# Performance work log

Hardware: AMD Instinct MI355X
Metric: run time of the kernel (lower is better)

The kernel has to match this reference:

```python
"""One inference step (prompt group + sample group) of a 2-layer hybrid post-norm decoder trunk.

Per layer (DeepNorm post-norm, alpha = (2*DEPTH)**0.25):
  x <- LN_a(alpha*x + 0.5*SwiGLU_a(x))                      (macaron half-step FFN #1)
  x <- LN_m(alpha*x + W_out[ sig(g_A)*PoolBranch + sig(g_B)*GLABranch ])
  x <- LN_b(alpha*x + 0.5*SwiGLU_b(x))                      (macaron half-step FFN #2)
Both token mixers read the same normalised x through ONE combined input projection whose
columns are split into: pool input u | GLA q | GLA k | GLA v | GLA low-rank decay | GLA output
gate r | branch gate A | branch gate B.

Inputs:
  x_prompt  (BATCH, SEQ, D_MODEL)          new sequences, positions 0..SEQ-1
  x_sample  (DEC_BATCH, DEC_SEQ, D_MODEL)  new tokens at positions PAST_LEN..PAST_LEN+DEC_SEQ-1
  state_pool (DEPTH, DEC_BATCH, POOL_BUF, POOL_WIDTH)     last 15 pooling-input rows
  state_gla  (DEPTH, DEC_BATCH, GLA_HEADS, GLA_DK, GLA_DV) GLA recurrent matrix state
  weights (leading DEPTH axis).
Returns the tuple:
  y_prompt        (BATCH, SEQ, D_MODEL)
  y_sample        (DEC_BATCH, DEC_SEQ, D_MODEL)
  new_pool_prompt (DEPTH, BATCH, POOL_BUF, POOL_WIDTH)
  new_gla_prompt  (DEPTH, BATCH, GLA_HEADS, GLA_DK, GLA_DV)
  new_pool_sample (DEPTH, DEC_BATCH, POOL_BUF, POOL_WIDTH)
  new_gla_sample  (DEPTH, DEC_BATCH, GLA_HEADS, GLA_DK, GLA_DV)
"""
import math
import jax, jax.numpy as jnp
from jax import lax
import numpy as np

D_MODEL = 2048
BATCH = 4
SEQ = 2048
DEPTH = 2
DEC_BATCH = 128
DEC_SEQ = 8
PAST_LEN = 16384

POOL_WINDOWS = (2, 4, 8, 16)
POOL_GROUPS = 4
POOL_WIDTH = D_MODEL // 2
POOL_GW = POOL_WIDTH // POOL_GROUPS
POOL_OUT_GW = D_MODEL // POOL_GROUPS
POOL_BUF = max(POOL_WINDOWS) - 1
GLA_HEADS = 4
GLA_DK = D_MODEL // 2 // GLA_HEADS
GLA_DV = D_MODEL // GLA_HEADS
GLA_K = GLA_HEADS * GLA_DK
GLA_V = GLA_HEADS * GLA_DV
GLA_RANK = 16
GLA_TAU = 16.0
GLA_CHUNK = 64
D_FF = 5632
LN_EPS = 1e-5
HEAD_NORM_EPS = 1e-6
ALPHA = (2 * DEPTH) ** 0.25
BETA = (8 * DEPTH) ** -0.25
IN_WIDTH = POOL_WIDTH + 2 * GLA_K + GLA_V + GLA_RANK + GLA_V + 2 * D_MODEL


def _layer_norm(x, g, b):
    xf = x.astype(jnp.float32)
    mu = jnp.mean(xf, axis=-1, keepdims=True)
    xc = xf - mu
    var = jnp.mean(xc * xc, axis=-1, keepdims=True)
    return (xc * lax.rsqrt(var + LN_EPS) * g + b).astype(x.dtype)


def _swiglu(x, w_in, w_out):
    gate, up = jnp.split(x @ w_in, 2, axis=-1)
    return (jax.nn.silu(gate) * up) @ w_out


def _split_proj(h):
    sizes = (POOL_WIDTH, GLA_K, GLA_K, GLA_V, GLA_RANK, GLA_V, D_MODEL, D_MODEL)
    idx = [int(i) for i in np.cumsum(sizes)[:-1]]
    return jnp.split(h, idx, axis=-1)


def _pool_mixer(u, buf, start, pool_w, pool_scale):
    """u (B,T,POOL_WIDTH), buf (B,POOL_BUF,POOL_WIDTH) -> (B,T,D_MODEL), new buf."""
    B, T, P = u.shape
    ext = jnp.concatenate([buf.astype(u.dtype), u], axis=1)
    cs = jnp.cumsum(jnp.concatenate([jnp.zeros((B, 1, P), jnp.float32),
                                     ext.astype(jnp.float32)], axis=1), axis=1)
    off = POOL_BUF + 1
    pos = start + jnp.arange(T)
    outs = []
    for g, w in enumerate(POOL_WINDOWS):
        sl = slice(g * POOL_GW, (g + 1) * POOL_GW)
        win_sum = cs[:, off:off + T, sl] - cs[:, off - w:off - w + T, sl]
        cnt = jnp.minimum(w, pos + 1).astype(jnp.float32)[None, :, None]
        outs.append(win_sum / cnt - u[:, :, sl].astype(jnp.float32))
    pooled = jnp.stack(outs, axis=2).astype(u.dtype)
    y = jnp.einsum('btgc,gcd->btgd', pooled, pool_w).reshape(B, T, D_MODEL) * pool_scale
    return y, ext[:, -POOL_BUF:]


def _gla(q, k, v, loga, S0):
    """Per-token GLA recurrence S_t = diag(a_t) S_{t-1} + k_t^T v_t, o_t = q_t S_t, evaluated in chunks.
    q,k,loga (B,T,H,DK); v (B,T,H,DV); S0 (B,H,DK,DV)."""
    B, T, H, _ = q.shape
    C = math.gcd(T, GLA_CHUNK)
    n = T // C

    def to_chunks(a):
        return a.astype(jnp.float32).reshape(B, n, C, H, a.shape[-1]).transpose(1, 0, 3, 2, 4)

    mask = jnp.tril(jnp.ones((C, C), bool))[None, None, :, :, None]

    def step(S, inp):
        qc, kc, vc, lc = inp
        b = jnp.cumsum(lc, axis=2)
        o_inter = jnp.einsum('bhik,bhkv->bhiv', qc * jnp.exp(b), S)
        diff = b[:, :, :, None, :] - b[:, :, None, :, :]
        decay = jnp.exp(jnp.where(mask, diff, -jnp.inf))
        A = jnp.einsum('bhik,bhjk,bhijk->bhij', qc, kc, decay)
        o = o_inter + jnp.einsum('bhij,bhjv->bhiv', A, vc)
        b_last = b[:, :, -1:, :]
        S_new = jnp.exp(b_last[:, :, 0, :])[..., None] * S + \
            jnp.einsum('bhjk,bhjv->bhkv', kc * jnp.exp(b_last - b), vc)
        return S_new, o

    S_fin, o = lax.scan(step, S0.astype(jnp.float32),
                        (to_chunks(q), to_chunks(k), to_chunks(v), to_chunks(loga)))
    o = o.transpose(1, 0, 3, 2, 4).reshape(B, T, H, v.shape[-1])
    return o, S_fin.astype(S0.dtype)


def _token_mix(x, pool_buf, gla_state, start, w_in, pool_w, pool_scale, a_up, a_bias,
               head_g, w_gla_out, w_out):
    B, T, _ = x.shape
    u, q, k, v, a_lo, r, g_a, g_b = _split_proj(x @ w_in)
    y_a, new_buf = _pool_mixer(u, pool_buf, start, pool_w, pool_scale)
    loga = jax.nn.log_sigmoid((a_lo @ a_up + a_bias).astype(jnp.float32)) / GLA_TAU
    heads = lambda t, d: t.reshape(B, T, GLA_HEADS, d)
    o, new_S = _gla(heads(q, GLA_DK) * GLA_DK ** -0.5, heads(k, GLA_DK), heads(v, GLA_DV),
                    heads(loga, GLA_DK), gla_state)
    o = o * lax.rsqrt(jnp.mean(o * o, axis=-1, keepdims=True) + HEAD_NORM_EPS)
    o = (o.reshape(B, T, GLA_V) * head_g).astype(x.dtype)
    y_b = (o * jax.nn.silu(r)) @ w_gla_out
    merged = jax.nn.sigmoid(g_a) * y_a + jax.nn.sigmoid(g_b) * y_b
    return merged @ w_out, new_buf, new_S


def _trunk(x, pool_bufs, gla_states, start, ln_g, ln_b, w_ffn_in, w_ffn_out, w_in, pool_w,
           pool_scale, a_up, a_bias, head_g, w_gla_out, w_out):
    new_bufs, new_states = [], []
    for l in range(DEPTH):
        x = _layer_norm(ALPHA * x + 0.5 * _swiglu(x, w_ffn_in[l, 0], w_ffn_out[l, 0]),
                        ln_g[l, 0], ln_b[l, 0])
        m, nb, ns = _token_mix(x, pool_bufs[l], gla_states[l], start, w_in[l], pool_w[l],
                               pool_scale[l], a_up[l], a_bias[l], head_g[l], w_gla_out[l], w_out[l])
        x = _layer_norm(ALPHA * x + m, ln_g[l, 1], ln_b[l, 1])
        x = _layer_norm(ALPHA * x + 0.5 * _swiglu(x, w_ffn_in[l, 1], w_ffn_out[l, 1]),
                        ln_g[l, 2], ln_b[l, 2])
        new_bufs.append(nb)
        new_states.append(ns)
    return x, jnp.stack(new_bufs), jnp.stack(new_states)


def setup_inputs(seed: int = 0) -> dict:
    key = jax.random.key(seed)
    ks = jax.random.split(key, 18)
    nrm = lambda k, shape, scale: jax.random.normal(k, shape, jnp.float32) * scale
    return {
        "x_prompt": nrm(ks[0], (BATCH, SEQ, D_MODEL), 1.0),
        "x_sample": nrm(ks[1], (DEC_BATCH, DEC_SEQ, D_MODEL), 1.0),
        "state_pool": nrm(ks[2], (DEPTH, DEC_BATCH, POOL_BUF, POOL_WIDTH), 1.0),
        "state_gla": nrm(ks[3], (DEPTH, DEC_BATCH, GLA_HEADS, GLA_DK, GLA_DV), 0.5),
        "ln_g": 1.0 + nrm(ks[4], (DEPTH, 3, D_MODEL), 0.02),
        "ln_b": nrm(ks[5], (DEPTH, 3, D_MODEL), 0.01),
        "w_ffn_in": nrm(ks[6], (DEPTH, 2, D_MODEL, 2 * D_FF), D_MODEL ** -0.5),
        "w_ffn_out": nrm(ks[7], (DEPTH, 2, D_FF, D_MODEL), BETA * D_FF ** -0.5),
        "w_in": nrm(ks[8], (DEPTH, D_MODEL, IN_WIDTH), D_MODEL ** -0.5),
        "pool_w": nrm(ks[9], (DEPTH, POOL_GROUPS, POOL_GW, POOL_OUT_GW), POOL_GW ** -0.5),
        "pool_scale": 1.0 + nrm(ks[10], (DEPTH, D_MODEL), 0.02),
        "a_up": nrm(ks[11], (DEPTH, GLA_RANK, GLA_K), GLA_RANK ** -0.5),
        "a_bias": nrm(ks[12], (DEPTH, GLA_K), 0.1),
        "head_g": 1.0 + nrm(ks[13], (DEPTH, GLA_V), 0.02),
        "w_gla_out": nrm(ks[14], (DEPTH, GLA_V, D_MODEL), GLA_V ** -0.5),
        "w_out": nrm(ks[15], (DEPTH, D_MODEL, D_MODEL), BETA * D_MODEL ** -0.5),
    }


def reference(x_prompt, x_sample, state_pool, state_gla, ln_g, ln_b, w_ffn_in, w_ffn_out,
              w_in, pool_w, pool_scale, a_up, a_bias, head_g, w_gla_out, w_out):
    B = x_prompt.shape[0]
    zero_pool = jnp.zeros((DEPTH, B, POOL_BUF, POOL_WIDTH), x_prompt.dtype)
    zero_gla = jnp.zeros((DEPTH, B, GLA_HEADS, GLA_DK, GLA_DV), state_gla.dtype)
    y_prompt, new_pool_prompt, new_gla_prompt = _trunk(
        x_prompt, zero_pool, zero_gla, 0, ln_g, ln_b, w_ffn_in, w_ffn_out, w_in, pool_w,
        pool_scale, a_up, a_bias, head_g, w_gla_out, w_out)
    y_sample, new_pool_sample, new_gla_sample = _trunk(
        x_sample, state_pool, state_gla, PAST_LEN, ln_g, ln_b, w_ffn_in, w_ffn_out, w_in, pool_w,
        pool_scale, a_up, a_bias, head_g, w_gla_out, w_out)
    return (y_prompt, y_sample, new_pool_prompt, new_gla_prompt, new_pool_sample, new_gla_sample)
```

## Files before the change

### kernel.hip

```cpp
#include <hip/hip_runtime.h>
#include <cstdio>
#include <cstdint>

#ifndef MK_PER_PHASE
#define MK_PER_PHASE 0
#endif

namespace pg8 {
#define PG8_LAS __attribute__((address_space(3)))
typedef unsigned short bf16_t;
typedef short bf16x8 __attribute__((ext_vector_type(8)));
typedef float f32x4 __attribute__((ext_vector_type(4)));
typedef unsigned u32x4 __attribute__((ext_vector_type(4)));
typedef unsigned u32x2 __attribute__((ext_vector_type(2)));
constexpr int BM = 256, BK = 64, HALF = 128, HTB = HALF * BK * 2  , STAGE_BYTES = 8 * HTB, NXCD = 8, WGM = 8;

__host__ __device__ __forceinline__ int lds_byte(int r, int c) { const int st = (r >> 4) * 2 + (c >> 5), rr = r & 15, cc = c & 31, ob = rr * 64 + cc * 2; return st * 1024 + (ob ^ (((ob >> 9) & 1) << 5)); }
__host__ __device__ __forceinline__ void stage_rc(int b, int& R, int& C) { const int st = b / 1024, sb = b % 1024, swz = sb ^ (((sb >> 9) & 1) << 5); R = (st >> 1) * 16 + swz / 64; C = (st & 1) * 32 + (swz % 64) / 2; }
__host__ __device__ __forceinline__ int perm32(int rho) { const int n = rho >> 4, i = rho & 15; return 8 * (i >> 2) + 4 * n + (i & 3); }

struct Unit { int pm, pn; };
struct Gemm { const bf16_t* A; const bf16_t* Bt; int M, N, K, lda, ldb, a_shift, a_mul; };

struct StaticOrder {
    int nM, nN, nwg, G, c;
    __host__ __device__ void init(int M, int N, int G_, int c_) { nM = M / BM; nN = N / BM; nwg = nM * nN; G = G_; c = c_; }
    __host__ __device__ bool next(int i, Unit& u) const {
        const long L = (long)i * G + c; if (L >= nwg) return false;
        int wgid = (int)L; { const int q = nwg / NXCD, r = nwg % NXCD, xcd = wgid % NXCD, off = wgid / NXCD; wgid = (xcd < r ? xcd * (q + 1) : r * (q + 1) + (xcd - r) * q) + off; }
        const int nig = WGM * nN, gid = wgid / nig, fm = gid * WGM, gsz = (nM - fm) < WGM ? (nM - fm) : WGM;
        u.pm = fm + ((wgid % nig) % gsz); u.pn = (wgid % nig) / gsz; return true;
    }
    __device__ __forceinline__ void a_ready(const Unit&) const {}
    __device__ __forceinline__ void done(const Unit&) const {}
};

__device__ __forceinline__ unsigned cvt_pk_bf16(float lo, float hi) { unsigned r; asm volatile("v_cvt_pk_bf16_f32 %0, %1, %2" : "=v"(r) : "v"(lo), "v"(hi)); return r; }
__device__ __forceinline__ float bf_lo(unsigned w) { return __uint_as_float(w << 16); }
__device__ __forceinline__ float bf_hi(unsigned w) { return __uint_as_float(w & 0xffff0000u); }
__device__ __forceinline__ float sigmoidf_(float x) { return __builtin_amdgcn_rcpf(1.0f + __expf(-x)); }
__device__ __forceinline__ float siluf_(float x) { return x * sigmoidf_(x); }


struct EpiBf16 {
    static constexpr bool PERM = true;
    bf16_t* O; int ldc;
    __device__ __forceinline__ void operator()(const f32x4 (&acc)[2][2][4][2], const Unit& u, int wr, int wc, int fr, int fq) const {
        const int row0 = u.pm * BM + wr * 64 + fr, col0 = u.pn * BM + wc * 32 + 8 * fq;
#pragma unroll
        for (int ai = 0; ai < 2; ++ai)
#pragma unroll
            for (int m = 0; m < 4; ++m) { bf16_t* rowp = O + (size_t)(row0 + ai * HALF + m * 16) * ldc + col0;
#pragma unroll
                for (int bj = 0; bj < 2; ++bj) { const f32x4 v0 = acc[ai][bj][m][0], v1 = acc[ai][bj][m][1];
                    u32x4 w; w.x = cvt_pk_bf16(v0[0], v0[1]); w.y = cvt_pk_bf16(v0[2], v0[3]); w.z = cvt_pk_bf16(v1[0], v1[1]); w.w = cvt_pk_bf16(v1[2], v1[3]);
                    *(u32x4*)(rowp + bj * HALF) = w; } }
    }
};
struct EpiSwiGLU {
    static constexpr bool PERM = true;
    bf16_t* O; int ldc;
    __device__ __forceinline__ void operator()(const f32x4 (&acc)[2][2][4][2], const Unit& u, int wr, int wc, int fr, int fq) const {
        const int row0 = u.pm * BM + wr * 64 + fr, col0 = u.pn * HALF + wc * 32 + 8 * fq;
#pragma unroll
        for (int ai = 0; ai < 2; ++ai)
#pragma unroll
            for (int m = 0; m < 4; ++m) { bf16_t* rowp = O + (size_t)(row0 + ai * HALF + m * 16) * ldc + col0;
                float o[8];
#pragma unroll
                for (int n = 0; n < 2; ++n)
#pragma unroll
                    for (int e = 0; e < 4; ++e) o[4 * n + e] = siluf_(acc[ai][0][m][n][e]) * acc[ai][1][m][n][e];
                u32x4 w; w.x = cvt_pk_bf16(o[0], o[1]); w.y = cvt_pk_bf16(o[2], o[3]); w.z = cvt_pk_bf16(o[4], o[5]); w.w = cvt_pk_bf16(o[6], o[7]);
                *(u32x4*)rowp = w; }
    }
};
struct EpiResid {
    static constexpr bool PERM = false;
    float* Y; const float* resA; const float* resB; int split; float alpha, s;
    __device__ __forceinline__ void operator()(const f32x4 (&acc)[2][2][4][2], const Unit& u, int wr, int wc, int fr, int fq) const {
        const int row0 = u.pm * BM + wr * 64 + fr, col0 = u.pn * BM + wc * 32 + 4 * fq;
        const float* rbase = (u.pm * BM < split) ? resA + (size_t)row0 * 2048 : resB + (size_t)(row0 - split) * 2048;
#pragma unroll
        for (int ai = 0; ai < 2; ++ai)
#pragma unroll
            for (int m = 0; m < 4; ++m) { const size_t ro = (size_t)(ai * HALF + m * 16) * 2048 + col0; float* yp = Y + (size_t)row0 * 2048 + ro; const float* rp = rbase + ro;
#pragma unroll
                for (int bj = 0; bj < 2; ++bj)
#pragma unroll
                    for (int n = 0; n < 2; ++n) { const f32x4 r = *(const f32x4*)(rp + bj * HALF + n * 16); *(f32x4*)(yp + bj * HALF + n * 16) = r * alpha + acc[ai][bj][m][n] * s; }
                asm volatile("" ::: "memory"); }
    }
};
struct EpiUqka {
    static constexpr bool PERM = true;
    bf16_t* HQ; float* ALO;
    __device__ __forceinline__ void operator()(const f32x4 (&acc)[2][2][4][2], const Unit& u, int wr, int wc, int fr, int fq) const {
        const int row0 = u.pm * BM + wr * 64 + fr;
        if (u.pn < 12) {
            const float sc = (u.pn >= 4 && u.pn < 8) ? 0.0625f : 1.0f; const int col0 = u.pn * BM + wc * 32 + 8 * fq;
#pragma unroll
            for (int ai = 0; ai < 2; ++ai)
#pragma unroll
                for (int m = 0; m < 4; ++m) { bf16_t* rowp = HQ + (size_t)(row0 + ai * HALF + m * 16) * 3072 + col0;
#pragma unroll
                    for (int bj = 0; bj < 2; ++bj) { const f32x4 v0 = acc[ai][bj][m][0] * sc, v1 = acc[ai][bj][m][1] * sc;
                        u32x4 w; w.x = cvt_pk_bf16(v0[0], v0[1]); w.y = cvt_pk_bf16(v0[2], v0[3]); w.z = cvt_pk_bf16(v1[0], v1[1]); w.w = cvt_pk_bf16(v1[2], v1[3]);
                        *(u32x4*)(rowp + bj * HALF) = w; } }
        } else if (wc == 0 && fq < 2) {
#pragma unroll
            for (int ai = 0; ai < 2; ++ai)
#pragma unroll
                for (int m = 0; m < 4; ++m) { float* rowp = ALO + (size_t)(row0 + ai * HALF + m * 16) * 16 + 8 * fq;
                    *(f32x4*)rowp = acc[ai][0][m][0]; *(f32x4*)(rowp + 4) = acc[ai][0][m][1]; }
        }
    }
};
struct EpiRgg {
    static constexpr bool PERM = true;
    bf16_t* HR;
    __device__ __forceinline__ void operator()(const f32x4 (&acc)[2][2][4][2], const Unit& u, int wr, int wc, int fr, int fq) const {
        const int row0 = u.pm * BM + wr * 64 + fr, col0 = u.pn * BM + wc * 32 + 8 * fq; const bool is_r = u.pn < 8;
#pragma unroll
        for (int ai = 0; ai < 2; ++ai)
#pragma unroll
            for (int m = 0; m < 4; ++m) { bf16_t* rowp = HR + (size_t)(row0 + ai * HALF + m * 16) * 6144 + col0;
#pragma unroll
                for (int bj = 0; bj < 2; ++bj) { float o[8];
#pragma unroll
                    for (int n = 0; n < 2; ++n)
#pragma unroll
                        for (int e = 0; e < 4; ++e) { const float x = acc[ai][bj][m][n][e], sg = sigmoidf_(x); o[4 * n + e] = is_r ? x * sg : sg; }
                    u32x4 w; w.x = cvt_pk_bf16(o[0], o[1]); w.y = cvt_pk_bf16(o[2], o[3]); w.z = cvt_pk_bf16(o[4], o[5]); w.w = cvt_pk_bf16(o[6], o[7]);
                    *(u32x4*)(rowp + bj * HALF) = w; } }
    }
};
struct EpiPool {
    static constexpr bool PERM = true;
    bf16_t* YA; const bf16_t* HR; const float* ps;
    __device__ __forceinline__ void operator()(const f32x4 (&acc)[2][2][4][2], const Unit& u, int wr, int wc, int fr, int fq) const {
        const int row0 = u.pm * BM + wr * 64 + fr, col0 = u.pn * BM + wc * 32 + 8 * fq;
#pragma unroll
        for (int bj = 0; bj < 2; ++bj) { const f32x4 pv0 = *(const f32x4*)(ps + col0 + bj * HALF), pv1 = *(const f32x4*)(ps + col0 + bj * HALF + 4);
#pragma unroll
        for (int ai = 0; ai < 2; ++ai)
#pragma unroll
            for (int m = 0; m < 4; ++m) { const size_t r = (size_t)(row0 + ai * HALF + m * 16);
                { const u32x4 g = *(const u32x4*)(HR + r * 6144 + 2048 + col0 + bj * HALF);
                    const f32x4 v0 = acc[ai][bj][m][0] * pv0, v1 = acc[ai][bj][m][1] * pv1;
                    u32x4 w; w.x = cvt_pk_bf16(v0[0] * bf_lo(g.x), v0[1] * bf_hi(g.x)); w.y = cvt_pk_bf16(v0[2] * bf_lo(g.y), v0[3] * bf_hi(g.y));
                    w.z = cvt_pk_bf16(v1[0] * bf_lo(g.z), v1[1] * bf_hi(g.z)); w.w = cvt_pk_bf16(v1[2] * bf_lo(g.w), v1[3] * bf_hi(g.w));
                    *(u32x4*)(YA + r * 2048 + col0 + bj * HALF) = w; }
                if (m & 1) asm volatile("" ::: "memory"); } }
    }
};
struct EpiMerge {
    static constexpr bool PERM = true;
    bf16_t* MG; const bf16_t* YA; const bf16_t* HR;
    __device__ __forceinline__ void operator()(const f32x4 (&acc)[2][2][4][2], const Unit& u, int wr, int wc, int fr, int fq) const {
        const int row0 = u.pm * BM + wr * 64 + fr, col0 = u.pn * BM + wc * 32 + 8 * fq;
#pragma unroll
        for (int ai = 0; ai < 2; ++ai)
#pragma unroll
            for (int m = 0; m < 4; ++m) { const size_t r = (size_t)(row0 + ai * HALF + m * 16);
#pragma unroll
                for (int bj = 0; bj < 2; ++bj) { const u32x4 g = *(const u32x4*)(HR + r * 6144 + 4096 + col0 + bj * HALF); const u32x4 y = *(const u32x4*)(YA + r * 2048 + col0 + bj * HALF);
                    const f32x4 v0 = acc[ai][bj][m][0], v1 = acc[ai][bj][m][1];
                    u32x4 w; w.x = cvt_pk_bf16(bf_lo(y.x) + v0[0] * bf_lo(g.x), bf_hi(y.x) + v0[1] * bf_hi(g.x)); w.y = cvt_pk_bf16(bf_lo(y.y) + v0[2] * bf_lo(g.y), bf_hi(y.y) + v0[3] * bf_hi(g.y));
                    w.z = cvt_pk_bf16(bf_lo(y.z) + v1[0] * bf_lo(g.z), bf_hi(y.z) + v1[1] * bf_hi(g.z)); w.w = cvt_pk_bf16(bf_lo(y.w) + v1[2] * bf_lo(g.w), bf_hi(y.w) + v1[3] * bf_hi(g.w));
                    *(u32x4*)(MG + r * 2048 + col0 + bj * HALF) = w; }
                asm volatile("" ::: "memory"); }
    }
};

template <class Epi, class Sched, bool ALIGN_EPI = true, bool SP2 = true>
__device__ __forceinline__ void gemm_phase(PG8_LAS unsigned char* lds, const Gemm g, const Sched& S, const Epi& E) {
    int tid_ = threadIdx.x; asm volatile("" : "+v"(tid_));
    const int tid = tid_, wid = __builtin_amdgcn_readfirstlane(tid >> 6), lane = tid & 63, wr = wid >> 2, wc = wid & 3, fr = lane & 15, fq = lane >> 4;
    const int K = g.K, nt = K / BK;
    unsigned voffA[2], voffB[2];
#pragma unroll
    for (int i = 0; i < 2; ++i) { int R, C; stage_rc(tid * 16 + i * 8192, R, C); const int Rb = Epi::PERM ? ((R & ~31) + perm32(R & 31)) : R;
        voffA[i] = (unsigned)(R * g.lda + C) * 2u; voffB[i] = (unsigned)(Rb * g.ldb + C) * 2u; }
    const size_t kstep = (size_t)(BK * 2);
    const size_t hstepA = (size_t)HALF * g.lda * 2, hstepB = (size_t)HALF * g.ldb * 2;
    const size_t tstepA = 2 * hstepA, tstepB = 2 * hstepB;
    const unsigned ldsw = (unsigned)wid * 1024u;
    const int aoff = lds_byte(wr * 64 + fr, fq * 8), boff = lds_byte(wc * 32 + fr, fq * 8);
#define PG8_SA(b, h) (((b) * 2 + (h)) * HTB)
#define PG8_SB(b, h) ((4 + (b) * 2 + (h)) * HTB)
#define PG8_STAGE(bufoff, gbase, voff) do { _Pragma("unroll") for (int _i = 0; _i < 2; ++_i) \
        __builtin_amdgcn_global_load_lds((const unsigned*)((const char*)(gbase) + (voff)[_i]), (PG8_LAS unsigned*)(lds + (bufoff) + ldsw + _i * 8192), 16, 0, 0); } while (0)
#define PG8_LDA(dst, b, h) do { _Pragma("unroll") for (int m = 0; m < 4; ++m) _Pragma("unroll") for (int k = 0; k < 2; ++k) dst[m][k] = *(const PG8_LAS bf16x8*)(lds + PG8_SA(b, h) + aoff + m * 2048 + k * 1024); } while (0)
#define PG8_LDB(dst, b, h) do { _Pragma("unroll") for (int n = 0; n < 2; ++n) _Pragma("unroll") for (int k = 0; k < 2; ++k) dst[n][k] = *(const PG8_LAS bf16x8*)(lds + PG8_SB(b, h) + boff + n * 2048 + k * 1024); } while (0)
#define PG8_MMA(ai, bj, At, Bt) do { __builtin_amdgcn_s_setprio(1); _Pragma("unroll") for (int m = 0; m < 4; ++m) _Pragma("unroll") for (int n = 0; n < 2; ++n) _Pragma("unroll") for (int k = 0; k < 2; ++k) \
        acc[ai][bj][m][n] = __builtin_amdgcn_mfma_f32_16x16x32_bf16(Bt[n][k], At[m][k], acc[ai][bj][m][n], 0, 0, 0); __builtin_amdgcn_s_setprio(0); } while (0)
#define PG8_WAIT_V(n) asm volatile("s_waitcnt vmcnt(" #n ")" ::: "memory")
#define PG8_WAIT_L(n) asm volatile("s_waitcnt lgkmcnt(" #n ")" ::: "memory")
#define PG8_BAR __builtin_amdgcn_s_barrier()
#define PG8_SCHED __builtin_amdgcn_sched_barrier(0)
#define PG8_APTR(u) ((const char*)g.A + (size_t)(u).pm * tstepA + (size_t)(((u).pn >> g.a_shift) * g.a_mul) * 2)
#define PG8_BPTR(u) ((const char*)g.Bt + (size_t)(u).pn * tstepB)
    Unit cur, nxt; int ui = 0;
    if (!S.next(0, cur)) return;
    f32x4 acc[2][2][4][2];
#pragma unroll
    for (int a = 0; a < 2; ++a)
#pragma unroll
        for (int b = 0; b < 2; ++b)
#pragma unroll
            for (int m = 0; m < 4; ++m)
#pragma unroll
                for (int n = 0; n < 2; ++n) acc[a][b][m][n] = (f32x4){0.f, 0.f, 0.f, 0.f};
    bf16x8 At[4][2], B0[2][2], B1[2][2];
    const char* cA = PG8_APTR(cur); const char* cB = PG8_BPTR(cur);
    S.a_ready(cur);
    if constexpr (SP2) {
        PG8_STAGE(PG8_SB(0, 0), cB, voffB); PG8_STAGE(PG8_SB(0, 1), cB + hstepB, voffB); PG8_STAGE(PG8_SA(0, 0), cA, voffA); PG8_STAGE(PG8_SA(0, 1), cA + hstepA, voffA);
        if (wr == 1) PG8_BAR;
        PG8_WAIT_V(2); PG8_BAR;
        PG8_STAGE(PG8_SB(1, 0), cB + kstep, voffB); PG8_STAGE(PG8_SA(1, 0), cA + kstep, voffA); PG8_STAGE(PG8_SB(1, 1), cB + hstepB + kstep, voffB);
        PG8_WAIT_V(6); PG8_BAR;
    } else {
        PG8_STAGE(PG8_SB(0, 0), cB, voffB); PG8_STAGE(PG8_SA(0, 0), cA, voffA); PG8_STAGE(PG8_SB(0, 1), cB + hstepB, voffB); PG8_STAGE(PG8_SA(0, 1), cA + hstepA, voffA);
        if (wr == 1) PG8_BAR;
        PG8_WAIT_V(4); PG8_BAR;
        PG8_STAGE(PG8_SB(1, 0), cB + kstep, voffB); PG8_STAGE(PG8_SA(1, 0), cA + kstep, voffA); PG8_STAGE(PG8_SB(1, 1), cB + hstepB + kstep, voffB);
        PG8_WAIT_V(6); PG8_BAR;
    }
    for (;;) {
        const bool has_next = S.next(ui + 1, nxt);
        const char* nA = has_next ? PG8_APTR(nxt) : cA; const char* nB = has_next ? PG8_BPTR(nxt) : cB;
        for (int t = 0; t < nt; t += 2) {
            const bool last = (t == nt - 2);
            const char* a1 = cA + (size_t)(t + 1) * kstep;
            const char* a2 = last ? nA : cA + (size_t)(t + 2) * kstep; const char* b2 = last ? nB : cB + (size_t)(t + 2) * kstep;
            const char* a3 = a2 + kstep; const char* b3 = b2 + kstep;
            if (last && has_next) S.a_ready(nxt);
            if constexpr (SP2) {
            PG8_LDB(B0, 0, 0); PG8_LDB(B1, 0, 1); PG8_SCHED; PG8_LDA(At, 0, 0); PG8_STAGE(PG8_SA(1, 1), a1 + hstepA, voffA);
            PG8_WAIT_V(8); PG8_WAIT_L(0); PG8_BAR; PG8_MMA(0, 0, At, B0); PG8_MMA(0, 1, At, B1); PG8_BAR; PG8_SCHED;
            PG8_LDA(At, 0, 1); PG8_STAGE(PG8_SB(0, 0), b2, voffB); PG8_STAGE(PG8_SB(0, 1), b2 + hstepB, voffB); PG8_STAGE(PG8_SA(0, 0), a2, voffA);
            PG8_WAIT_V(8); PG8_WAIT_L(0); PG8_BAR; PG8_MMA(1, 0, At, B0); PG8_MMA(1, 1, At, B1); PG8_BAR; PG8_SCHED;
            PG8_LDB(B0, 1, 0); PG8_LDB(B1, 1, 1); PG8_SCHED; PG8_LDA(At, 1, 0); PG8_STAGE(PG8_SA(0, 1), a2 + hstepA, voffA);
            PG8_WAIT_V(8); PG8_WAIT_L(0); PG8_BAR; PG8_MMA(0, 0, At, B0); PG8_MMA(0, 1, At, B1); PG8_BAR; PG8_SCHED;
            PG8_LDA(At, 1, 1); PG8_STAGE(PG8_SB(1, 0), b3, voffB); PG8_STAGE(PG8_SB(1, 1), b3 + hstepB, voffB); PG8_STAGE(PG8_SA(1, 0), a3, voffA);
            PG8_WAIT_V(8); PG8_WAIT_L(0); PG8_BAR; PG8_MMA(1, 0, At, B0); PG8_MMA(1, 1, At, B1); PG8_BAR; PG8_SCHED;
            } else {
            PG8_LDB(B0, 0, 0); PG8_SCHED; PG8_LDA(At, 0, 0); PG8_STAGE(PG8_SA(1, 1), a1 + hstepA, voffA);
            PG8_WAIT_L(8); PG8_BAR; PG8_WAIT_L(0); PG8_MMA(0, 0, At, B0); PG8_BAR; PG8_SCHED;
            PG8_LDB(B1, 0, 1); PG8_STAGE(PG8_SB(0, 0), b2, voffB);
            PG8_BAR; PG8_WAIT_L(0); PG8_MMA(0, 1, At, B1); PG8_BAR;
            PG8_LDA(At, 0, 1); PG8_STAGE(PG8_SA(0, 0), a2, voffA);
            PG8_BAR; PG8_WAIT_L(0); PG8_MMA(1, 0, At, B0); PG8_BAR; PG8_SCHED;
            PG8_STAGE(PG8_SB(0, 1), b2 + hstepB, voffB);
            PG8_WAIT_V(6); PG8_BAR; PG8_MMA(1, 1, At, B1); PG8_BAR;
            PG8_LDB(B0, 1, 0); PG8_SCHED; PG8_LDA(At, 1, 0); PG8_STAGE(PG8_SA(0, 1), a2 + hstepA, voffA);
            PG8_WAIT_L(8); PG8_BAR; PG8_WAIT_L(0); PG8_MMA(0, 0, At, B0); PG8_BAR; PG8_SCHED;
            PG8_LDB(B1, 1, 1); PG8_STAGE(PG8_SB(1, 0), b3, voffB);
            PG8_BAR; PG8_WAIT_L(0); PG8_MMA(0, 1, At, B1); PG8_BAR;
            PG8_LDA(At, 1, 1); PG8_STAGE(PG8_SA(1, 0), a3, voffA);
            PG8_BAR; PG8_WAIT_L(0); PG8_MMA(1, 0, At, B0); PG8_BAR; PG8_SCHED;
            PG8_STAGE(PG8_SB(1, 1), b3 + hstepB, voffB);
            PG8_WAIT_V(6); PG8_BAR; PG8_MMA(1, 1, At, B1); PG8_BAR;
            }
        }
        if constexpr (ALIGN_EPI) { if (wr == 0) PG8_BAR; }
        E(acc, cur, wr, wc, fr, fq); S.done(cur);
        if (!has_next) break;
#pragma unroll
        for (int a = 0; a < 2; ++a)
#pragma unroll
            for (int b = 0; b < 2; ++b)
#pragma unroll
                for (int m = 0; m < 4; ++m)
#pragma unroll
                    for (int n = 0; n < 2; ++n) acc[a][b][m][n] = (f32x4){0.f, 0.f, 0.f, 0.f};
        cur = nxt; cA = nA; cB = nB; ++ui;
        if constexpr (ALIGN_EPI) { if (wr == 1) PG8_BAR; }
    }
    PG8_WAIT_V(0);
    if constexpr (!ALIGN_EPI) { if (wr == 0) PG8_BAR; }
    PG8_BAR;
#undef PG8_SA
#undef PG8_SB
#undef PG8_STAGE
#undef PG8_LDA
#undef PG8_LDB
#undef PG8_MMA
#undef PG8_WAIT_V
#undef PG8_WAIT_L
#undef PG8_BAR
#undef PG8_SCHED
#undef PG8_APTR
#undef PG8_BPTR
}
}

constexpr int NWAVES = 8;
constexpr int D = 2048, MP = 8192, MS = 1024, M = MP + MS;
constexpr int SEQ = 2048, NB = 4, DECB = 128, DECT = 8;
constexpr int FF = 5632, FF2 = 2 * FF, INW = 11280;
constexpr int PW = 1024, PBUF = 15;
constexpr int GH = 4, DK = 256, DV = 512, GK = 1024, GV = 2048, RANK = 16;
constexpr float LN_EPS = 1e-5f, HN_EPS = 1e-6f;
constexpr float ALPHA = 1.41421356237309515f;
constexpr int NCHUNK = 256;

constexpr size_t O_Y = 0, O_NPP = (size_t)M * D, O_NGP = O_NPP + (size_t)2 * NB * PBUF * PW, O_NPS = O_NGP + (size_t)2 * NB * GH * DK * DV,
                 O_NGS = O_NPS + (size_t)2 * DECB * PBUF * PW, O_END = O_NGS + (size_t)2 * DECB * GH * DK * DV;

constexpr size_t MiB = 1u << 20;
constexpr size_t WS_CTL = 0, CTL_ZERO_BYTES = 1 * MiB;
constexpr size_t SZ_WFI = (size_t)FF2 * D * 2, SZ_WFO = (size_t)D * FF * 2, SZ_WUQKA = (size_t)3328 * D * 2, SZ_WV = (size_t)D * D * 2, SZ_WRGG = (size_t)6144 * D * 2,
                 SZ_WPOOL = (size_t)2048 * 256 * 2, SZ_WSQ = (size_t)D * D * 2;
constexpr size_t WS_WFI = 1 * MiB;
constexpr size_t WS_WFO = WS_WFI + 4 * SZ_WFI;
constexpr size_t WS_WUQKA = WS_WFO + 4 * SZ_WFO;
constexpr size_t WS_WV = WS_WUQKA + 2 * SZ_WUQKA;
constexpr size_t WS_WRGG = WS_WV + 2 * SZ_WV;
constexpr size_t WS_WPOOL = WS_WRGG + 2 * SZ_WRGG;
constexpr size_t WS_WGO = WS_WPOOL + 2 * SZ_WPOOL;
constexpr size_t WS_WO = WS_WGO + 2 * SZ_WSQ;
constexpr size_t WS_XF = WS_WO + 2 * SZ_WSQ;
constexpr size_t WS_XB = WS_XF + (size_t)M * D * 4;
constexpr size_t WS_Y = WS_XB + (size_t)M * D * 2;
constexpr size_t WS_ACT = WS_Y + (size_t)M * D * 4;
constexpr size_t WS_HQ = WS_ACT + (size_t)M * FF * 2;
constexpr size_t WS_HR = WS_HQ + (size_t)M * 3072 * 2;
constexpr size_t WS_VT = WS_HR + (size_t)M * 6144 * 2;
constexpr size_t WS_ALO = WS_VT + (size_t)M * D * 2;
constexpr size_t WS_POOLED = WS_ALO + 1 * MiB;
constexpr size_t WS_QT = WS_POOLED + (size_t)M * 1024 * 2;
constexpr size_t WS_KT = WS_QT + (size_t)M * 1024 * 2;
constexpr size_t WS_KHT = WS_KT + (size_t)M * 1024 * 2;
constexpr size_t WS_GDEC = WS_KHT + (size_t)M * 1024 * 2;
constexpr size_t WS_ORAW = WS_GDEC + 1 * MiB;
constexpr size_t WS_OG = WS_ORAW + (size_t)M * D * 4;
constexpr size_t WS_YA = WS_OG + (size_t)M * D * 2;
constexpr size_t WS_MG = WS_YA + (size_t)M * D * 2;
constexpr size_t WS_END = WS_MG + (size_t)M * D * 2;
constexpr int CW_BAR = 4096;
constexpr int CW_QUEUE = 16384;

constexpr int RING_BYTES = 135168;
constexpr int LDSCTL_OFF = RING_BYTES, MISC_OFF = LDSCTL_OFF + 320;
constexpr int LDS_BYTES = 147456;

#define GAS __attribute__((address_space(1)))
#define LAS __attribute__((address_space(3)))
typedef unsigned short bf16;
typedef unsigned v4u __attribute__((ext_vector_type(4)));
typedef unsigned v2u __attribute__((ext_vector_type(2)));
typedef float f32x4 __attribute__((ext_vector_type(4)));
typedef float f32x2 __attribute__((ext_vector_type(2)));
typedef short bf16x8 __attribute__((ext_vector_type(8)));
typedef short bf16x4 __attribute__((ext_vector_type(4)));
typedef GAS unsigned gu32;
#define RLX_AGENT __ATOMIC_RELAXED, __HIP_MEMORY_SCOPE_AGENT
#define LDS_WAIT() asm volatile("s_waitcnt lgkmcnt(0)" ::: "memory")
#define VM_WAIT() asm volatile("s_waitcnt vmcnt(0)" ::: "memory")
__device__ __forceinline__ unsigned f2bf(float f) { unsigned u = __builtin_bit_cast(unsigned, f); return (u + 0x7fffu + ((u >> 16) & 1u)) >> 16; }
__device__ __forceinline__ unsigned pk2(float lo, float hi) { return pg8::cvt_pk_bf16(lo, hi); }
__device__ __forceinline__ float bf2f(bf16 b) { return __uint_as_float(((unsigned)b) << 16); }

#define XB_TMO      128
#define XB_XCNT(j)  (256  + 64 * (j))
#define XB_XSUB(j)  (1280 + 64 * (j))
#define XB_XGEN(j)  (2304 + 64 * (j))
#define XB_TOP      3328
#define XB_TOPGEN   3392
#define XCD_BAR_WORDS 3456
#define XB_SPIN_CAP (1u << 20)

__device__ __forceinline__ unsigned xb_ld(unsigned* p)              { return __hip_atomic_load(p, __ATOMIC_RELAXED, __HIP_MEMORY_SCOPE_AGENT); }
__device__ __forceinline__ unsigned xb_add(unsigned* p, unsigned v) { return __hip_atomic_fetch_add(p, v, __ATOMIC_RELAXED, __HIP_MEMORY_SCOPE_AGENT); }
__device__ __forceinline__ unsigned xb_xcc_id() { return (unsigned)__builtin_amdgcn_s_getreg((3 << 11) | 20) & 0xFu; }
#define XB_SPIN(cond, bar) do { unsigned _sp = 0; while (cond) { __builtin_amdgcn_s_sleep(1); \
    if ((++_sp & 255u) == 0u) { if (xb_ld(&(bar)[XB_TMO])) break; if (_sp > XB_SPIN_CAP) { atomicAdd(&(bar)[XB_TMO], 1u); break; } } } } while (0)

struct XcdBarrier { unsigned* bar; unsigned x; volatile LAS unsigned* st; };

__device__ __forceinline__ XcdBarrier xcd_barrier_post(unsigned* bar, volatile LAS unsigned* st) {
    XcdBarrier b; b.bar = bar; b.x = xb_xcc_id(); b.st = st;
    if (threadIdx.x == 0) (void)xb_add(&bar[XB_XCNT(b.x)], 1u);
    return b;
}
__device__ __forceinline__ void xcd_barrier_complete(unsigned* bar, unsigned x, unsigned& nloc, unsigned& nx) {
    const unsigned G = gridDim.x * gridDim.y * gridDim.z;
    unsigned sum, cnt, mine, sp = 0u;
    for (;;) {
        sum = 0u; cnt = 0u; mine = 0u;
#pragma unroll
        for (unsigned j = 0; j < 16; ++j) { const unsigned c = xb_ld(&bar[XB_XCNT(j)]); sum += c; cnt += (c > 0u) ? 1u : 0u; mine = (j == x) ? c : mine; }
        if (sum == G) break;
        __builtin_amdgcn_s_sleep(1);
        if ((++sp & 255u) == 0u) { if (xb_ld(&bar[XB_TMO])) break; if (sp > XB_SPIN_CAP) { atomicAdd(&bar[XB_TMO], 1u); break; } }
    }
    nloc = mine > 0u ? mine : 1u; nx = cnt > 0u ? cnt : 1u;
}
__device__ __forceinline__ void xcd_barrier(const XcdBarrier& b) {
    asm volatile("s_waitcnt vmcnt(0)" ::: "memory");
    __syncthreads();
    if (threadIdx.x == 0) {
        unsigned* bar = b.bar;
        __builtin_amdgcn_s_waitcnt(0);
        unsigned nloc = b.st[0], nx = b.st[1];
        if (nloc == 0u) { xcd_barrier_complete(bar, b.x, nloc, nx); b.st[0] = nloc; b.st[1] = nx; }
        const unsigned old = xb_add(&bar[XB_XSUB(b.x)], 1u);
        const unsigned gen = old / nloc;
        if (old + 1u == (gen + 1u) * nloc) {
            __builtin_amdgcn_fence(__ATOMIC_RELEASE, "agent");
            asm volatile("s_waitcnt vmcnt(0)" ::: "memory");
            const unsigned og = xb_add(&bar[XB_TOP], 1u);
            const unsigned tg = og / nx;
            if (og + 1u == (tg + 1u) * nx) xb_add(&bar[XB_TOPGEN], 1u);
            else XB_SPIN(xb_ld(&bar[XB_TOPGEN]) == tg, bar);
            __builtin_amdgcn_fence(__ATOMIC_ACQUIRE, "agent");
            xb_add(&bar[XB_XGEN(b.x)], 1u);
            asm volatile("s_waitcnt vmcnt(0)" ::: "memory");
        } else {
            XB_SPIN(xb_ld(&bar[XB_XGEN(b.x)]) == gen, bar);
            __builtin_amdgcn_fence(__ATOMIC_ACQUIRE, "agent");
            asm volatile("s_waitcnt vmcnt(0)" ::: "memory");
        }
    }
    __syncthreads();
}

struct Args { const float* in[16]; float* out; unsigned char* ws; int ph_lo, ph_hi; };
extern __shared__ __attribute__((aligned(16))) unsigned char lds_raw[];
constexpr int TAB_OFF = LDSCTL_OFF + 64;
#define LDSB ((LAS unsigned char*)lds_raw)
__device__ __forceinline__ GAS unsigned char* tab_ptr(int i) {
    volatile LAS unsigned* t = (volatile LAS unsigned*)(LDSB + TAB_OFF) + 2 * i;
    const unsigned lo = __builtin_amdgcn_readfirstlane(t[0]), hi = __builtin_amdgcn_readfirstlane(t[1]);
    return (GAS unsigned char*)(((unsigned long long)hi << 32) | lo);
}
#define TP(T, i) ((T*)tab_ptr(i))
#define TID ((int)threadIdx.x)
#define LANE ((int)(threadIdx.x & 63))
#define WAVE (__builtin_amdgcn_readfirstlane((int)(threadIdx.x >> 6)))
#define GRID ((int)gridDim.x)
#define BID ((int)blockIdx.x)
struct Frame {};
__device__ __forceinline__ int opaque_tid() { int t = threadIdx.x; asm volatile("" : "+v"(t)); return t; }
#define PHASE_IDS const int tid_o = opaque_tid(), lane_o = tid_o & 63, wave_o = __builtin_amdgcn_readfirstlane(tid_o >> 6)
__device__ __forceinline__ float wave_sum(float v) {
#pragma unroll
    for (int o = 1; o < 64; o <<= 1) v += __shfl_xor(v, o);
    return v;
}

__device__ __forceinline__ void transpose_item(const float* W, int ldw, int k0, int n0, bf16* WT, int ldd, int dst_row0, LAS float* scr, int lane) {
#pragma unroll 8
    for (int i = 0; i < 32; ++i) { const int kk = 2 * i + (lane >> 5); scr[kk * 33 + (lane & 31)] = W[(size_t)(k0 + kk) * ldw + n0 + (lane & 31)]; }
    LDS_WAIT(); asm volatile("" ::: "memory");
    const int c = lane & 7;
#pragma unroll
    for (int j = 0; j < 4; ++j) { const int n = (lane >> 3) + 8 * j; const LAS float* s = scr + (8 * c) * 33 + n;
        v4u o; o.x = pk2(s[0 * 33], s[1 * 33]); o.y = pk2(s[2 * 33], s[3 * 33]); o.z = pk2(s[4 * 33], s[5 * 33]); o.w = pk2(s[6 * 33], s[7 * 33]);
        *(GAS v4u*)(WT + (size_t)(dst_row0 + n) * ldd + k0 + 8 * c) = o; }
    LDS_WAIT(); asm volatile("" ::: "memory");
}
constexpr int IT_FI = (D / 64) * (FF2 / 32);
constexpr int IT_FO = (FF / 64) * (D / 32);
constexpr int IT_UQK = (D / 64) * (3072 / 32);
constexpr int IT_ALO = (D / 64);
constexpr int IT_V = (D / 64) * (2048 / 32);
constexpr int IT_RGG = (D / 64) * (6144 / 32);
constexpr int IT_POOL = 4 * (256 / 64) * (512 / 32);
constexpr int IT_SQ = (D / 64) * (D / 32);
constexpr int IT_LAYER = 2 * IT_FI + 2 * IT_FO + IT_UQK + IT_ALO + IT_V + IT_RGG + IT_POOL + 2 * IT_SQ;

__device__ __forceinline__ void p0_prologue(Frame& F) {
    PHASE_IDS;
    unsigned char* const ws = TP(unsigned char, 17);
    LAS float* scr = (LAS float*)(LDSB + wave_o * 16384);
    const int gw = BID * NWAVES + wave_o, NGW = GRID * NWAVES;
    const float* w_ffn_in = TP(const float, 6); const float* w_ffn_out = TP(const float, 7); const float* w_in = TP(const float, 8); const float* pool_w = TP(const float, 9);
    const float* w_gla_out = TP(const float, 14); const float* w_out = TP(const float, 15);
    for (int it = gw; it < 2 * IT_LAYER; it += NGW) {
        const int l = it / IT_LAYER; int r = it % IT_LAYER;
        if (r < 2 * IT_FI) { const int f = r / IT_FI; r %= IT_FI; const int nblk = FF2 / 32, kb = r / nblk, nb = r % nblk, n0 = 32 * nb, seg = n0 / FF, c = n0 % FF;
            transpose_item(w_ffn_in + (size_t)(l * 2 + f) * D * FF2, FF2, 64 * kb, n0, (bf16*)(ws + WS_WFI + (size_t)(l * 2 + f) * SZ_WFI), D, 256 * (c / 128) + 128 * seg + (c % 128), scr, lane_o); continue; }
        r -= 2 * IT_FI;
        if (r < 2 * IT_FO) { const int f = r / IT_FO; r %= IT_FO; const int nblk = D / 32, kb = r / nblk, nb = r % nblk;
            transpose_item(w_ffn_out + (size_t)(l * 2 + f) * FF * D, D, 64 * kb, 32 * nb, (bf16*)(ws + WS_WFO + (size_t)(l * 2 + f) * SZ_WFO), FF, 32 * nb, scr, lane_o); continue; }
        r -= 2 * IT_FO;
        const float* wi = w_in + (size_t)l * D * INW;
        if (r < IT_UQK) { const int nblk = 3072 / 32, kb = r / nblk, nb = r % nblk;
            transpose_item(wi, INW, 64 * kb, 32 * nb, (bf16*)(ws + WS_WUQKA + (size_t)l * SZ_WUQKA), D, 32 * nb, scr, lane_o); continue; }
        r -= IT_UQK;
        if (r < IT_ALO) { transpose_item(wi, INW, 64 * r, 5120, (bf16*)(ws + WS_WUQKA + (size_t)l * SZ_WUQKA), D, 3072, scr, lane_o); continue; }
        r -= IT_ALO;
        if (r < IT_V) { const int nblk = 2048 / 32, kb = r / nblk, nb = r % nblk;
            transpose_item(wi, INW, 64 * kb, 3072 + 32 * nb, (bf16*)(ws + WS_WV + (size_t)l * SZ_WV), D, 32 * nb, scr, lane_o); continue; }
        r -= IT_V;
        if (r < IT_RGG) { const int nblk = 6144 / 32, kb = r / nblk, nb = r % nblk;
            transpose_item(wi, INW, 64 * kb, 5136 + 32 * nb, (bf16*)(ws + WS_WRGG + (size_t)l * SZ_WRGG), D, 32 * nb, scr, lane_o); continue; }
        r -= IT_RGG;
        if (r < IT_POOL) { const int g = r / 64, rr = r % 64, kb = rr / 16, nb = rr % 16;
            transpose_item(pool_w + (size_t)(l * 4 + g) * 256 * 512, 512, 64 * kb, 32 * nb, (bf16*)(ws + WS_WPOOL + (size_t)l * SZ_WPOOL), 256, g * 512 + 32 * nb, scr, lane_o); continue; }
        r -= IT_POOL;
        if (r < IT_SQ) { const int nblk = D / 32, kb = r / nblk, nb = r % nblk;
            transpose_item(w_gla_out + (size_t)l * D * D, D, 64 * kb, 32 * nb, (bf16*)(ws + WS_WGO + (size_t)l * SZ_WSQ), D, 32 * nb, scr, lane_o); continue; }
        r -= IT_SQ;
        { const int nblk = D / 32, kb = r / nblk, nb = r % nblk;
            transpose_item(w_out + (size_t)l * D * D, D, 64 * kb, 32 * nb, (bf16*)(ws + WS_WO + (size_t)l * SZ_WSQ), D, 32 * nb, scr, lane_o); }
    }
    for (int l = 0; l < 2; ++l) { GAS v4u* z = (GAS v4u*)(ws + WS_WUQKA + (size_t)l * SZ_WUQKA + (size_t)3104 * D * 2); const int n16 = (3328 - 3104) * D * 2 / 16;
        for (int i = gw * 64 + lane_o; i < n16; i += NGW * 64) z[i] = (v4u){0u, 0u, 0u, 0u}; }
    const float* xp = TP(const float, 0); const float* xs = TP(const float, 1); bf16* XB = (bf16*)(ws + WS_XB);
    for (int m = gw; m < M; m += NGW) { const float* src = m < MP ? xp + (size_t)m * D : xs + (size_t)(m - MP) * D;
        const GAS f32x4* xr = (const GAS f32x4*)src + lane_o; GAS v2u* o8 = (GAS v2u*)(XB + (size_t)m * D) + lane_o;
#pragma unroll
        for (int j = 0; j < 8; ++j) { const f32x4 v = xr[64 * j]; o8[64 * j] = (v2u){pk2(v.x, v.y), pk2(v.z, v.w)}; } }
}

__device__ __forceinline__ void ln_phase(Frame& F, const float* Y, const float* g, const float* b, float* outF, bf16* outB) {
    PHASE_IDS;
    const int gw = BID * NWAVES + wave_o, NGW = GRID * NWAVES;
    for (int m = gw; m < M; m += NGW) {
        const GAS f32x4* xr = (const GAS f32x4*)(Y + (size_t)m * D) + lane_o;
        f32x4 v[8]; float s = 0.f;
#pragma unroll
        for (int j = 0; j < 8; ++j) { v[j] = xr[64 * j]; s += (v[j].x + v[j].y) + (v[j].z + v[j].w); }
        const float mean = wave_sum(s) * (1.f / D); float s2 = 0.f;
#pragma unroll
        for (int j = 0; j < 8; ++j) { v[j] = v[j] - mean; s2 += (v[j].x * v[j].x + v[j].y * v[j].y) + (v[j].z * v[j].z + v[j].w * v[j].w); }
        const float rstd = 1.f / sqrtf(wave_sum(s2) * (1.f / D) + LN_EPS);
        GAS f32x4* of = (GAS f32x4*)(outF + (size_t)m * D) + lane_o;
#pragma unroll
        for (int j = 0; j < 8; ++j) { const f32x4 gg = *((const f32x4*)g + lane_o + 64 * j), bb = *((const f32x4*)b + lane_o + 64 * j);
            v[j] = v[j] * rstd * gg + bb; of[64 * j] = v[j]; }
        if (outB) { GAS v2u* o8 = (GAS v2u*)(outB + (size_t)m * D) + lane_o;
#pragma unroll
            for (int j = 0; j < 8; ++j) o8[64 * j] = (v2u){pk2(v[j].x, v[j].y), pk2(v[j].z, v[j].w)}; }
    }
}

__device__ __forceinline__ void prepass_phase(Frame& F, int l) {
    PHASE_IDS;
    unsigned char* const ws = TP(unsigned char, 17); float* const outp = TP(float, 16);
    LAS float* tile = (LAS float*)(LDSB + wave_o * 16640);
    const int gw = BID * NWAVES + wave_o, NGW = GRID * NWAVES, lane = lane_o;
    const bf16* HQ = (const bf16*)(ws + WS_HQ); const float* ALO = (const float*)(ws + WS_ALO);
    bf16* QT = (bf16*)(ws + WS_QT); bf16* KT = (bf16*)(ws + WS_KT); bf16* KHT = (bf16*)(ws + WS_KHT); bf16* PO = (bf16*)(ws + WS_POOLED); float* GD = (float*)(ws + WS_GDEC);
    const float* state_pool = TP(const float, 2) + (size_t)l * DECB * PBUF * PW; const float* a_up = TP(const float, 11) + (size_t)l * RANK * GK; const float* a_bias = TP(const float, 12) + (size_t)l * GK;
    float* NPP = outp + O_NPP + (size_t)l * NB * PBUF * PW; float* NPS = outp + O_NPS + (size_t)l * DECB * PBUF * PW;
    for (int it = gw; it < 4096; it += NGW) {
        const bool samp = it >= 2048; const int r = it & 2047, cb = r & 15, cid = r >> 4;
        const int b = samp ? cid : (cid >> 5), ci = samp ? 0 : (cid & 31);
        const int t0 = samp ? MP + 8 * b : b * SEQ + 64 * ci, ntok = samp ? 8 : 64, pos0 = samp ? 0 : 64 * ci;
        const int c = 64 * cb + lane;
        float aup[16];
#pragma unroll
        for (int j = 0; j < 16; ++j) aup[j] = a_up[j * GK + c];
        const float ab = a_bias[c];
        float alo[16];
        { const int tr = lane < ntok ? lane : ntok - 1; const GAS f32x4* ap = (const GAS f32x4*)(ALO + (size_t)(t0 + tr) * 16);
#pragma unroll
          for (int j = 0; j < 4; ++j) { const f32x4 v = ap[j]; alo[4 * j] = v.x; alo[4 * j + 1] = v.y; alo[4 * j + 2] = v.z; alo[4 * j + 3] = v.w; } }
        const int w = 2 << (c >> 8);
        float wsum = 0.f;
        for (int j = 1; j < w; ++j) { const int p = pos0 - j;
            float e;
            if (p >= 0) e = bf2f(HQ[(size_t)(t0 - j) * 3072 + c]);
            else e = samp ? state_pool[((size_t)b * PBUF + (PBUF + p)) * PW + c] : 0.f;
            wsum += e; }
        if (samp) { for (int j = 0; j < 7; ++j) NPS[((size_t)b * PBUF + j) * PW + c] = state_pool[((size_t)b * PBUF + 8 + j) * PW + c]; }
        float bs = 0.f;
        for (int t = 0; t < ntok; ++t) {
            float z = ab;
#pragma unroll
            for (int j = 0; j < 16; ++j) z += __uint_as_float(__builtin_amdgcn_readlane(__float_as_uint(alo[j]), t)) * aup[j];
            const float la = -(fmaxf(-z, 0.f) + log1pf(__expf(-fabsf(z)))) * 0.0625f;
            bs += la;
            const size_t row = (size_t)(t0 + t);
            const float uq = bf2f(HQ[row * 3072 + c]), qv = bf2f(HQ[row * 3072 + 1024 + c]), kv = bf2f(HQ[row * 3072 + 2048 + c]);
            const float eb = __expf(bs), enb = __expf(-bs);
            QT[row * 1024 + c] = (bf16)f2bf(qv * eb);
            const float kt = kv * enb;
            KT[row * 1024 + c] = (bf16)f2bf(kt);
            tile[lane * 65 + t] = kt;
            wsum += uq;
            const int pos = pos0 + t; const float cnt = samp ? (float)w : (float)(pos + 1 < w ? pos + 1 : w);
            PO[row * 1024 + c] = (bf16)f2bf(wsum / cnt - uq);
            { const int p = pos - w + 1; float e;
              if (p >= 0) e = bf2f(HQ[(size_t)(t0 + t - w + 1) * 3072 + c]);
              else e = samp ? state_pool[((size_t)b * PBUF + (PBUF + p)) * PW + c] : 0.f;
              wsum -= e; }
            if (samp) NPS[((size_t)b * PBUF + 7 + t) * PW + c] = uq;
            else if (ci == 31 && t >= 49) NPP[((size_t)b * PBUF + (t - 49)) * PW + c] = uq;
        }
        const float gl = __expf(bs);
        GD[(size_t)((samp ? 128 : 0) + cid) * 1024 + c] = gl;
        LDS_WAIT(); asm volatile("" ::: "memory");
        const int tg = lane & 7;
#pragma unroll
        for (int i = 0; i < 8; ++i) { const int ch = 8 * i + (lane >> 3); const float gch = __shfl(gl, ch);
            if (8 * tg < ntok) { const LAS float* s = tile + ch * 65 + 8 * tg;
                v4u o; o.x = pk2(s[0] * gch, s[1] * gch); o.y = pk2(s[2] * gch, s[3] * gch); o.z = pk2(s[4] * gch, s[5] * gch); o.w = pk2(s[6] * gch, s[7] * gch);
                *(GAS v4u*)(KHT + (size_t)(64 * cb + ch) * M + t0 + 8 * tg) = o; } }
        LDS_WAIT(); asm volatile("" ::: "memory");
    }
}

constexpr int GL_QS = 0, GL_QS_STRIDE = 528, GL_KH = 64 * GL_QS_STRIDE, GL_KH_STRIDE = 144, GL_AL = GL_KH + 256 * GL_KH_STRIDE, GL_AL_STRIDE = 144, GL_END = GL_AL + 64 * GL_AL_STRIDE;
static_assert(GL_END <= RING_BYTES, "GLA LDS");
__device__ __forceinline__ void gla_prompt_unit(Frame& F, int l, int u) {
    PHASE_IDS;
    unsigned char* const ws = TP(unsigned char, 17); float* const outp = TP(float, 16);
    const int b = u >> 4, h = (u >> 2) & 3, vq = u & 3, w = wave_o, lane = lane_o, l15 = lane & 15, q = lane >> 4, tid = tid_o;
    const bf16* QT = (const bf16*)(ws + WS_QT); const bf16* KT = (const bf16*)(ws + WS_KT); const bf16* KHT = (const bf16*)(ws + WS_KHT); const bf16* VT = (const bf16*)(ws + WS_VT);
    const float* GD = (const float*)(ws + WS_GDEC); float* ORAW = (float*)(ws + WS_ORAW);
    const int vcol0 = h * 512 + vq * 128 + 16 * w;
    LAS unsigned char* lds = LDSB;
    f32x4 S[16];
#pragma unroll
    for (int i = 0; i < 16; ++i) S[i] = (f32x4){0.f, 0.f, 0.f, 0.f};
    for (int ci = 0; ci < 32; ++ci) {
        const int t0 = b * SEQ + 64 * ci;
        __syncthreads();
#pragma unroll
        for (int i = 0; i < 4; ++i) { const int p = tid + 512 * i, row = p >> 5, cs = p & 31;
            const v4u v = *(const GAS v4u*)(QT + (size_t)(t0 + row) * 1024 + h * 256 + cs * 8);
            *(LAS v4u*)(lds + GL_QS + row * GL_QS_STRIDE + cs * 16) = v; }
#pragma unroll
        for (int i = 0; i < 4; ++i) { const int p = tid + 512 * i, row = p >> 3, cs = p & 7;
            const v4u v = *(const GAS v4u*)(KHT + (size_t)(h * 256 + row) * M + t0 + cs * 8);
            *(LAS v4u*)(lds + GL_KH + row * GL_KH_STRIDE + cs * 16) = v; }
        bf16x8 vf[2];
#pragma unroll
        for (int s = 0; s < 2; ++s) vf[s] = *(const GAS bf16x8*)(VT + (size_t)(vcol0 + l15) * M + t0 + 32 * s + 8 * q);
        __syncthreads();
        {
            const int it = w >> 1;
#pragma unroll
            for (int jj = 0; jj < 2; ++jj) { const int jt = 2 * (w & 1) + jj;
                f32x4 acc = (f32x4){0.f, 0.f, 0.f, 0.f};
                if (jt <= it) {
#pragma unroll
                    for (int s = 0; s < 8; ++s) {
                        const bf16x8 af = *(const LAS bf16x8*)(lds + GL_QS + (16 * it + l15) * GL_QS_STRIDE + (32 * s + 8 * q) * 2);
                        const bf16x8 bfr = *(const GAS bf16x8*)(KT + (size_t)(t0 + 16 * jt + l15) * 1024 + h * 256 + 32 * s + 8 * q);
                        acc = __builtin_amdgcn_mfma_f32_16x16x32_bf16(af, bfr, acc, 0, 0, 0);
                    }
                }
#pragma unroll
                for (int r = 0; r < 4; ++r) { const int i = 16 * it + 4 * q + r, j = 16 * jt + l15; const float v = (j <= i) ? acc[r] : 0.f;
                    *(LAS bf16*)(lds + GL_AL + i * GL_AL_STRIDE + j * 2) = (bf16)f2bf(v); }
            }
        }
        __syncthreads();
        f32x4 oT[4];
#pragma unroll
        for (int it = 0; it < 4; ++it) oT[it] = (f32x4){0.f, 0.f, 0.f, 0.f};
#pragma unroll
        for (int s = 0; s < 8; ++s) {
            bf16x8 sf; { const f32x4 x0 = S[2 * s], x1 = S[2 * s + 1]; v4u wv; wv.x = pk2(x0[0], x0[1]); wv.y = pk2(x0[2], x0[3]); wv.z = pk2(x1[0], x1[1]); wv.w = pk2(x1[2], x1[3]); sf = __builtin_bit_cast(bf16x8, wv); }
#pragma unroll
            for (int it = 0; it < 4; ++it) {
                const LAS unsigned char* qp = lds + GL_QS + (16 * it + l15) * GL_QS_STRIDE + (32 * s + 4 * q) * 2;
                const v2u lo = *(const LAS v2u*)qp, hi = *(const LAS v2u*)(qp + 32);
                const bf16x8 qf = __builtin_bit_cast(bf16x8, (v4u){lo.x, lo.y, hi.x, hi.y});
                oT[it] = __builtin_amdgcn_mfma_f32_16x16x32_bf16(sf, qf, oT[it], 0, 0, 0);
            }
        }
#pragma unroll
        for (int s = 0; s < 2; ++s)
#pragma unroll
            for (int it = 0; it < 4; ++it) {
                const bf16x8 af = *(const LAS bf16x8*)(lds + GL_AL + (16 * it + l15) * GL_AL_STRIDE + (32 * s + 8 * q) * 2);
                oT[it] = __builtin_amdgcn_mfma_f32_16x16x32_bf16(vf[s], af, oT[it], 0, 0, 0);
            }
#pragma unroll
        for (int it = 0; it < 4; ++it) *(GAS f32x4*)(ORAW + (size_t)(t0 + 16 * it + l15) * 2048 + vcol0 + 4 * q) = oT[it];
        const float* gp = GD + (size_t)(b * 32 + ci) * 1024 + h * 256 + 4 * q;
#pragma unroll
        for (int kt = 0; kt < 16; ++kt) {
            const f32x4 gv = *(const GAS f32x4*)(gp + 16 * kt);
            f32x4 acc = S[kt] * gv;
#pragma unroll
            for (int s = 0; s < 2; ++s) {
                const bf16x8 kf = *(const LAS bf16x8*)(lds + GL_KH + (16 * kt + l15) * GL_KH_STRIDE + (32 * s + 8 * q) * 2);
                acc = __builtin_amdgcn_mfma_f32_16x16x32_bf16(kf, vf[s], acc, 0, 0, 0);
            }
            S[kt] = acc;
        }
    }
    float* NG = outp + O_NGP + ((size_t)((l * NB + b) * GH + h) * DK) * DV;
#pragma unroll
    for (int kt = 0; kt < 16; ++kt)
#pragma unroll
        for (int r = 0; r < 4; ++r) NG[(size_t)(16 * kt + 4 * q + r) * DV + vq * 128 + 16 * w + l15] = S[kt][r];
}

constexpr int GS_REC = 0, GS_REC_STRIDE = 20  , GS_A = 256 * GS_REC_STRIDE * 4, GS_KT = GS_A + 64 * 4, GS_RED = GS_KT + 8 * 257 * 4, GS_END = GS_RED + 4 * 8 * 512 * 4;
static_assert(GS_END <= RING_BYTES, "GLA sample LDS");
__device__ __forceinline__ void gla_sample_unit(Frame& F, int l, int u) {
    PHASE_IDS;
    unsigned char* const ws = TP(unsigned char, 17); float* const outp = TP(float, 16);
    const int b = u >> 2, h = u & 3, tid = tid_o;
    const bf16* QT = (const bf16*)(ws + WS_QT); const bf16* KT = (const bf16*)(ws + WS_KT); const bf16* KHT = (const bf16*)(ws + WS_KHT); const bf16* VT = (const bf16*)(ws + WS_VT);
    const float* GD = (const float*)(ws + WS_GDEC); float* ORAW = (float*)(ws + WS_ORAW);
    const float* S0 = TP(const float, 3) + ((size_t)((l * DECB + b) * GH + h) * DK) * DV; float* S1 = outp + O_NGS + ((size_t)((l * DECB + b) * GH + h) * DK) * DV;
    LAS float* rec = (LAS float*)(LDSB + GS_REC);
    LAS float* Am = (LAS float*)(LDSB + GS_A);
    LAS float* kts = (LAS float*)(LDSB + GS_KT);
    LAS float* red = (LAS float*)(LDSB + GS_RED);
    const int row0 = MP + 8 * b;
    __syncthreads();
    { const int i = tid >> 6, k4 = (tid & 63) * 4;
      const v2u qw = *(const GAS v2u*)(QT + (size_t)(row0 + i) * 1024 + h * 256 + k4); const v2u kw = *(const GAS v2u*)(KT + (size_t)(row0 + i) * 1024 + h * 256 + k4);
      rec[(k4 + 0) * GS_REC_STRIDE + i] = pg8::bf_lo(qw.x); rec[(k4 + 1) * GS_REC_STRIDE + i] = pg8::bf_hi(qw.x); rec[(k4 + 2) * GS_REC_STRIDE + i] = pg8::bf_lo(qw.y); rec[(k4 + 3) * GS_REC_STRIDE + i] = pg8::bf_hi(qw.y);
      kts[i * 257 + k4 + 0] = pg8::bf_lo(kw.x); kts[i * 257 + k4 + 1] = pg8::bf_hi(kw.x); kts[i * 257 + k4 + 2] = pg8::bf_lo(kw.y); kts[i * 257 + k4 + 3] = pg8::bf_hi(kw.y); }
    if (tid < 256) { const int k = tid; const v4u kh = *(const GAS v4u*)(KHT + (size_t)(h * 256 + k) * M + row0);
      LAS float* rp = rec + k * GS_REC_STRIDE + 8;
      rp[0] = pg8::bf_lo(kh.x); rp[1] = pg8::bf_hi(kh.x); rp[2] = pg8::bf_lo(kh.y); rp[3] = pg8::bf_hi(kh.y); rp[4] = pg8::bf_lo(kh.z); rp[5] = pg8::bf_hi(kh.z); rp[6] = pg8::bf_lo(kh.w); rp[7] = pg8::bf_hi(kh.w);
      rp[8] = GD[(size_t)(128 + b) * 1024 + h * 256 + k]; }
    __syncthreads();
    if (tid < 64) { const int i = tid >> 3, j = tid & 7; float s = 0.f;
      if (j <= i) for (int k = 0; k < 256; ++k) s += rec[k * GS_REC_STRIDE + i] * kts[j * 257 + k];
      Am[tid] = s; }
    const int c4 = tid & 127, kq = tid >> 7;
    float vv[8][4];
#pragma unroll
    for (int e = 0; e < 4; ++e) { const v4u t = *(const GAS v4u*)(VT + (size_t)(h * 512 + 4 * c4 + e) * M + row0);
        vv[0][e] = pg8::bf_lo(t.x); vv[1][e] = pg8::bf_hi(t.x); vv[2][e] = pg8::bf_lo(t.y); vv[3][e] = pg8::bf_hi(t.y); vv[4][e] = pg8::bf_lo(t.z); vv[5][e] = pg8::bf_hi(t.z); vv[6][e] = pg8::bf_lo(t.w); vv[7][e] = pg8::bf_hi(t.w); }
    f32x4 o[8];
#pragma unroll
    for (int i = 0; i < 8; ++i) o[i] = (f32x4){0.f, 0.f, 0.f, 0.f};
    const GAS f32x4* sp = (const GAS f32x4*)(S0 + (size_t)(64 * kq) * DV) + c4; GAS f32x4* dp = (GAS f32x4*)(S1 + (size_t)(64 * kq) * DV) + c4;
#pragma unroll 4
    for (int kk = 0; kk < 64; ++kk) {
        const f32x4 s0 = sp[(size_t)kk * (DV / 4)];
        const LAS f32x4* rp = (const LAS f32x4*)(rec + (64 * kq + kk) * GS_REC_STRIDE);
        const f32x4 q0 = rp[0], q1 = rp[1], k0 = rp[2], k1 = rp[3]; const float g = rec[(64 * kq + kk) * GS_REC_STRIDE + 16];
        f32x4 sn = s0 * g;
#pragma unroll
        for (int j = 0; j < 4; ++j) { const f32x4 v = (f32x4){vv[j][0], vv[j][1], vv[j][2], vv[j][3]}; sn += v * k0[j]; }
#pragma unroll
        for (int j = 0; j < 4; ++j) { const f32x4 v = (f32x4){vv[4 + j][0], vv[4 + j][1], vv[4 + j][2], vv[4 + j][3]}; sn += v * k1[j]; }
#pragma unroll
        for (int i = 0; i < 4; ++i) { o[i] += s0 * q0[i]; o[4 + i] += s0 * q1[i]; }
        dp[(size_t)kk * (DV / 4)] = sn;
    }
#pragma unroll
    for (int i = 0; i < 8; ++i) *(LAS f32x4*)(red + ((kq * 8 + i) * 512 + 4 * c4)) = o[i];
    __syncthreads();
#pragma unroll
    for (int rr = 0; rr < 2; ++rr) { const int idx = tid + 512 * rr, i = idx >> 7, cg = idx & 127;
        f32x4 acc = *(const LAS f32x4*)(red + ((0 * 8 + i) * 512 + 4 * cg)) + *(const LAS f32x4*)(red + ((1 * 8 + i) * 512 + 4 * cg)) + *(const LAS f32x4*)(red + ((2 * 8 + i) * 512 + 4 * cg)) + *(const LAS f32x4*)(red + ((3 * 8 + i) * 512 + 4 * cg));
        for (int j = 0; j <= i; ++j) { const float aij = Am[i * 8 + j];
            f32x4 vj;
#pragma unroll
            for (int e = 0; e < 4; ++e) vj[e] = bf2f(VT[(size_t)(h * 512 + 4 * cg + e) * M + row0 + j]);
            acc += vj * aij; }
        *(GAS f32x4*)(ORAW + (size_t)(row0 + i) * 2048 + h * 512 + 4 * cg) = acc; }
}

__device__ __forceinline__ void postnorm_phase(Frame& F, int l) {
    PHASE_IDS;
    unsigned char* const ws = TP(unsigned char, 17);
    const int gw = BID * NWAVES + wave_o, NGW = GRID * NWAVES, lane = lane_o;
    const float* ORAW = (const float*)(ws + WS_ORAW); const bf16* HR = (const bf16*)(ws + WS_HR); bf16* OG = (bf16*)(ws + WS_OG); const float* hg = TP(const float, 13) + (size_t)l * GV;
    for (int m = gw; m < M; m += NGW) {
        const GAS f32x4* orow = (const GAS f32x4*)(ORAW + (size_t)m * 2048);
        f32x4 v[8]; float rs[4];
#pragma unroll
        for (int hh = 0; hh < 4; ++hh) { v[2 * hh] = orow[hh * 128 + lane]; v[2 * hh + 1] = orow[hh * 128 + 64 + lane];
            float s = 0.f;
#pragma unroll
            for (int e = 0; e < 4; ++e) s += v[2 * hh][e] * v[2 * hh][e] + v[2 * hh + 1][e] * v[2 * hh + 1][e];
            rs[hh] = 1.f / sqrtf(wave_sum(s) * (1.f / 512.f) + HN_EPS); }
#pragma unroll
        for (int j = 0; j < 8; ++j) { const int col = (j >> 1) * 512 + (j & 1) * 256 + 4 * lane;
            const f32x4 g4 = *(const f32x4*)(hg + col); const v2u rw = *(const GAS v2u*)(HR + (size_t)m * 6144 + col);
            const f32x4 x = v[j] * rs[j >> 1] * g4;
            *(GAS v2u*)(OG + (size_t)m * 2048 + col) = (v2u){pk2(x[0] * pg8::bf_lo(rw.x), x[1] * pg8::bf_hi(rw.x)), pk2(x[2] * pg8::bf_lo(rw.y), x[3] * pg8::bf_hi(rw.y))}; }
    }
}

constexpr int N_PHASES = 27;
#define WSP(T, off) ((T*)(TP(unsigned char, 17) + (off)))
__global__ void __launch_bounds__(NWAVES * 64, 2) mega_fwd(Args args) {
    Frame F;
    for (int u = TID; u < (LDS_BYTES - LDSCTL_OFF) / 4; u += NWAVES * 64) ((LAS unsigned*)(LDSB + LDSCTL_OFF))[u] = 0u;
    __syncthreads();
    if (TID == 0) {
        LAS unsigned long long* tab = (LAS unsigned long long*)(LDSB + TAB_OFF);
#pragma unroll
        for (int i = 0; i < 16; ++i) tab[i] = (unsigned long long)args.in[i];
        tab[16] = (unsigned long long)args.out; tab[17] = (unsigned long long)args.ws;
    }
    const int lo = args.ph_lo, hi = args.ph_hi;
    __syncthreads();
    if (hi - lo > 1) (void)xcd_barrier_post(WSP(unsigned, WS_CTL) + CW_BAR, (volatile LAS unsigned*)(LDSB + MISC_OFF) + 8);
#define IN(k) (lo <= (k) && (k) < hi)
#define SEAM(k) do { if (IN(k) && IN((k) + 1)) { XcdBarrier bar_; bar_.bar = WSP(unsigned, WS_CTL) + CW_BAR; bar_.x = xb_xcc_id(); bar_.st = (volatile LAS unsigned*)(LDSB + MISC_OFF) + 8; xcd_barrier(bar_); } } while (0)
    int ph = 0;
#ifndef SKIP_P0
    if (IN(ph)) { p0_prologue(F); }
#endif
    SEAM(ph); ++ph;
#pragma unroll 1
    for (int l = 0; l < 2; ++l) {
#pragma unroll 1
        for (int f = 0; f < 2; ++f) {
            if (IN(ph)) {
#ifndef SKIP_FFI
                pg8::Gemm g{WSP(const bf16, WS_XB), WSP(const bf16, WS_WFI + (size_t)(l * 2 + f) * SZ_WFI), M, FF2, D, D, D, 31, 0};
                pg8::StaticOrder S; S.init(M, FF2, GRID, BID);
                pg8::EpiSwiGLU E{WSP(bf16, WS_ACT), FF};
                pg8::gemm_phase<pg8::EpiSwiGLU, pg8::StaticOrder>(LDSB, g, S, E);
#endif
            } SEAM(ph); ++ph;
            if (IN(ph)) {
#ifndef SKIP_FFO
                pg8::Gemm g{WSP(const bf16, WS_ACT), WSP(const bf16, WS_WFO + (size_t)(l * 2 + f) * SZ_WFO), M, D, FF, FF, FF, 31, 0};
                pg8::StaticOrder S; S.init(M, D, GRID, BID);
                const bool first = (l == 0 && f == 0);
                pg8::EpiResid E{WSP(float, WS_Y), first ? TP(const float, 0) : WSP(const float, WS_XF), first ? TP(const float, 1) : WSP(const float, WS_XF) + (size_t)MP * D, MP, ALPHA, 0.5f};
                pg8::gemm_phase<pg8::EpiResid, pg8::StaticOrder>(LDSB, g, S, E);
#endif
            } SEAM(ph); ++ph;
            if (IN(ph)) {
#ifndef SKIP_LN
                const int idx = (f == 0) ? 0 : 2; const bool fin = (l == 1 && f == 1);
                ln_phase(F, WSP(const float, WS_Y), TP(const float, 4) + (size_t)(l * 3 + idx) * D, TP(const float, 5) + (size_t)(l * 3 + idx) * D, fin ? TP(float, 16) + O_Y : WSP(float, WS_XF), fin ? nullptr : WSP(bf16, WS_XB));
#endif
            } SEAM(ph); ++ph;
            if (f == 0) {
                if (IN(ph)) {
#ifndef SKIP_UQKA
                    { pg8::Gemm g{WSP(const bf16, WS_XB), WSP(const bf16, WS_WUQKA + (size_t)l * SZ_WUQKA), M, 3328, D, D, D, 31, 0};
                      pg8::StaticOrder S; S.init(M, 3328, GRID, BID);
                      pg8::EpiUqka E{WSP(bf16, WS_HQ), WSP(float, WS_ALO)};
                      pg8::gemm_phase<pg8::EpiUqka, pg8::StaticOrder>(LDSB, g, S, E); }
#endif
#ifndef SKIP_RGG
                    { pg8::Gemm g{WSP(const bf16, WS_XB), WSP(const bf16, WS_WRGG + (size_t)l * SZ_WRGG), M, 6144, D, D, D, 31, 0};
                      pg8::StaticOrder S; S.init(M, 6144, GRID, (BID + GRID - 208) % GRID);
                      pg8::EpiRgg E{WSP(bf16, WS_HR)};
                      pg8::gemm_phase<pg8::EpiRgg, pg8::StaticOrder>(LDSB, g, S, E); }
#endif
#ifndef SKIP_VT
                    { pg8::Gemm g{WSP(const bf16, WS_WV + (size_t)l * SZ_WV), WSP(const bf16, WS_XB), D, M, D, D, D, 31, 0};
                      pg8::StaticOrder S; S.init(D, M, GRID, (BID + GRID - 48) % GRID);
                      pg8::EpiBf16 E{WSP(bf16, WS_VT), M};
                      pg8::gemm_phase<pg8::EpiBf16, pg8::StaticOrder>(LDSB, g, S, E); }
#endif
                } SEAM(ph); ++ph;
#ifndef SKIP_PRE
                if (IN(ph)) { prepass_phase(F, l); }
#endif
                SEAM(ph); ++ph;
                if (IN(ph)) {
#ifndef SKIP_GLAP
                    if (BID < 64) gla_prompt_unit(F, l, BID);
#endif
                    LAS unsigned* qslot = (LAS unsigned*)(LDSB + LDSCTL_OFF);
                    for (;;) {
                        __syncthreads();
                        if (TID == 0) qslot[0] = __hip_atomic_fetch_add(WSP(unsigned, WS_CTL) + CW_QUEUE + 64 * l, 1u, RLX_AGENT);
                        __syncthreads();
                        const unsigned u = ((volatile LAS unsigned*)qslot)[0];
                        if (u >= 512u) break;
#ifndef SKIP_GLAS
                        gla_sample_unit(F, l, (int)u);
#endif
                    }
                } SEAM(ph); ++ph;
                if (IN(ph)) {
#ifndef SKIP_POSTN
                    postnorm_phase(F, l);
#endif
                    __syncthreads();
#ifndef SKIP_POOL
                    int kpool = 256; asm volatile("" : "+s"(kpool));
                    pg8::Gemm g{WSP(const bf16, WS_POOLED), WSP(const bf16, WS_WPOOL + (size_t)l * SZ_WPOOL), M, D, kpool, 1024, 256, 1, 256};
                    pg8::StaticOrder S; S.init(M, D, GRID, BID);
                    pg8::EpiPool E{WSP(bf16, WS_YA), WSP(const bf16, WS_HR), TP(const float, 10) + (size_t)l * D};
                    pg8::gemm_phase<pg8::EpiPool, pg8::StaticOrder>(LDSB, g, S, E);
#endif
                } SEAM(ph); ++ph;
                if (IN(ph)) {
#ifndef SKIP_GO
                    pg8::Gemm g{WSP(const bf16, WS_OG), WSP(const bf16, WS_WGO + (size_t)l * SZ_WSQ), M, D, D, D, D, 31, 0};
                    pg8::StaticOrder S; S.init(M, D, GRID, BID);
                    pg8::EpiMerge E{WSP(bf16, WS_MG), WSP(const bf16, WS_YA), WSP(const bf16, WS_HR)};
                    pg8::gemm_phase<pg8::EpiMerge, pg8::StaticOrder>(LDSB, g, S, E);
#endif
                } SEAM(ph); ++ph;
                if (IN(ph)) {
#ifndef SKIP_WO
                    pg8::Gemm g{WSP(const bf16, WS_MG), WSP(const bf16, WS_WO + (size_t)l * SZ_WSQ), M, D, D, D, D, 31, 0};
                    pg8::StaticOrder S; S.init(M, D, GRID, BID);
                    pg8::EpiResid E{WSP(float, WS_Y), WSP(const float, WS_XF), WSP(const float, WS_XF) + (size_t)MP * D, MP, ALPHA, 1.0f};
                    pg8::gemm_phase<pg8::EpiResid, pg8::StaticOrder>(LDSB, g, S, E);
#endif
                } SEAM(ph); ++ph;
#ifndef SKIP_LN2
                if (IN(ph)) { ln_phase(F, WSP(const float, WS_Y), TP(const float, 4) + (size_t)(l * 3 + 1) * D, TP(const float, 5) + (size_t)(l * 3 + 1) * D, WSP(float, WS_XF), WSP(bf16, WS_XB)); }
#endif
                SEAM(ph); ++ph;
            }
        }
    }
#undef IN
#undef SEAM
}

extern "C" void kernel_launch(void* const* d_in, const int* in_sizes, int n_in, void* d_out, int out_size, void* d_ws, size_t ws_size, hipStream_t stream) {
    static int grid = 0;
    if (grid == 0) {
        if (n_in != 16 || (size_t)out_size != O_END || ws_size < WS_END) { fprintf(stderr, "kernel_launch: unexpected shapes (n_in %d out %d ws %zu need %zu)\n", n_in, out_size, ws_size, (size_t)WS_END); grid = -1; return; }
        int dev = 0, cus = 0, per_cu = 0;
        if (hipGetDevice(&dev) != hipSuccess || hipDeviceGetAttribute(&cus, hipDeviceAttributeMultiprocessorCount, dev) != hipSuccess) { grid = -1; return; }
        if (hipFuncSetAttribute((const void*)mega_fwd, hipFuncAttributeMaxDynamicSharedMemorySize, LDS_BYTES) != hipSuccess) { fprintf(stderr, "kernel_launch: hipFuncSetAttribute failed\n"); grid = -1; return; }
        if (hipOccupancyMaxActiveBlocksPerMultiprocessor(&per_cu, (const void*)mega_fwd, NWAVES * 64, LDS_BYTES) != hipSuccess || per_cu < 1)
            fprintf(stderr, "kernel_launch: occupancy query reports %d workgroups per CU\n", per_cu);
        (void)hipGetLastError();
        grid = cus;
    }
    if (grid < 0) return;
    if (hipMemsetAsync((char*)d_ws + WS_CTL, 0, CTL_ZERO_BYTES, stream) != hipSuccess) return;
    Args a{};
    for (int i = 0; i < 16; ++i) a.in[i] = (const float*)d_in[i];
    a.out = (float*)d_out; a.ws = (unsigned char*)d_ws;
#if MK_PER_PHASE
    for (int p = 0; p < N_PHASES; ++p) { a.ph_lo = p; a.ph_hi = p + 1; hipLaunchKernelGGL(mega_fwd, dim3(grid), dim3(NWAVES * 64), LDS_BYTES, stream, a); }
#else
    a.ph_lo = 0; a.ph_hi = N_PHASES;
    hipLaunchKernelGGL(mega_fwd, dim3(grid), dim3(NWAVES * 64), LDS_BYTES, stream, a);
#endif
}
```

Before: 5.836 ms.

## Software-pipeline GLA prompt chunk loads and prefetch sample state rows

The GLA prompt unit now prefetches the next chunk's Q, K, K-hat, decay and V tiles into registers while it computes the current chunk. K and the decay vector are staged in LDS instead of being read from global memory inside the MFMA loops, and LDS fragment reads are double-buffered with sched_barriers. The GLA sample unit prefetches state rows with nontemporal loads and reuses its V registers in the final reduction. The prepass batches its HQ loads eight tokens at a time. Per-phase repeat macros (default 1) are added for profiling. The changes cost more registers and LDS, which could lower occupancy.

```diff
diff --git a/kernel.hip b/kernel.hip
--- a/kernel.hip
+++ b/kernel.hip
@@ -571,28 +571,36 @@
             wsum += e; }
         if (samp) { for (int j = 0; j < 7; ++j) NPS[((size_t)b * PBUF + j) * PW + c] = state_pool[((size_t)b * PBUF + 8 + j) * PW + c]; }
         float bs = 0.f;
-        for (int t = 0; t < ntok; ++t) {
-            float z = ab;
-#pragma unroll
-            for (int j = 0; j < 16; ++j) z += __uint_as_float(__builtin_amdgcn_readlane(__float_as_uint(alo[j]), t)) * aup[j];
-            const float la = -(fmaxf(-z, 0.f) + log1pf(__expf(-fabsf(z)))) * 0.0625f;
-            bs += la;
-            const size_t row = (size_t)(t0 + t);
-            const float uq = bf2f(HQ[row * 3072 + c]), qv = bf2f(HQ[row * 3072 + 1024 + c]), kv = bf2f(HQ[row * 3072 + 2048 + c]);
-            const float eb = __expf(bs), enb = __expf(-bs);
-            QT[row * 1024 + c] = (bf16)f2bf(qv * eb);
-            const float kt = kv * enb;
-            KT[row * 1024 + c] = (bf16)f2bf(kt);
-            tile[lane * 65 + t] = kt;
-            wsum += uq;
-            const int pos = pos0 + t; const float cnt = samp ? (float)w : (float)(pos + 1 < w ? pos + 1 : w);
-            PO[row * 1024 + c] = (bf16)f2bf(wsum / cnt - uq);
-            { const int p = pos - w + 1; float e;
-              if (p >= 0) e = bf2f(HQ[(size_t)(t0 + t - w + 1) * 3072 + c]);
-              else e = samp ? state_pool[((size_t)b * PBUF + (PBUF + p)) * PW + c] : 0.f;
-              wsum -= e; }
-            if (samp) NPS[((size_t)b * PBUF + 7 + t) * PW + c] = uq;
-            else if (ci == 31 && t >= 49) NPP[((size_t)b * PBUF + (t - 49)) * PW + c] = uq;
+#pragma unroll 1
+        for (int tb = 0; tb < ntok; tb += 8) {
+            float uu[8], qq[8], kk[8], uo[8];
+#pragma unroll
+            for (int j = 0; j < 8; ++j) { const size_t row = (size_t)(t0 + tb + j);
+                uu[j] = bf2f(HQ[row * 3072 + c]); qq[j] = bf2f(HQ[row * 3072 + 1024 + c]); kk[j] = bf2f(HQ[row * 3072 + 2048 + c]);
+                const int p = pos0 + tb + j - w + 1;
+                if (p >= 0) uo[j] = bf2f(HQ[(size_t)(t0 + tb + j - w + 1) * 3072 + c]);
+                else uo[j] = samp ? state_pool[((size_t)b * PBUF + (PBUF + p)) * PW + c] : 0.f; }
+#pragma unroll
+            for (int j = 0; j < 8; ++j) { const int t = tb + j;
+                float z = ab;
+#pragma unroll
+                for (int r = 0; r < 16; ++r) z += __uint_as_float(__builtin_amdgcn_readlane(__float_as_uint(alo[r]), t)) * aup[r];
+                const float la = -(fmaxf(-z, 0.f) + log1pf(__expf(-fabsf(z)))) * 0.0625f;
+                bs += la;
+                const size_t row = (size_t)(t0 + t);
+                const float uq = uu[j], qv = qq[j], kv = kk[j];
+                const float eb = __expf(bs), enb = __expf(-bs);
+                QT[row * 1024 + c] = (bf16)f2bf(qv * eb);
+                const float kt = kv * enb;
+                KT[row * 1024 + c] = (bf16)f2bf(kt);
+                tile[lane * 65 + t] = kt;
+                wsum += uq;
+                const int pos = pos0 + t; const float cnt = samp ? (float)w : (float)(pos + 1 < w ? pos + 1 : w);
+                PO[row * 1024 + c] = (bf16)f2bf(wsum / cnt - uq);
+                wsum -= uo[j];
+                if (samp) NPS[((size_t)b * PBUF + 7 + t) * PW + c] = uq;
+                else if (ci == 31 && t >= 49) NPP[((size_t)b * PBUF + (t - 49)) * PW + c] = uq;
+            }
         }
         const float gl = __expf(bs);
         GD[(size_t)((samp ? 128 : 0) + cid) * 1024 + c] = gl;
@@ -607,11 +615,13 @@
     }
 }
 
-constexpr int GL_QS = 0, GL_QS_STRIDE = 528, GL_KH = 64 * GL_QS_STRIDE, GL_KH_STRIDE = 144, GL_AL = GL_KH + 256 * GL_KH_STRIDE, GL_AL_STRIDE = 144, GL_END = GL_AL + 64 * GL_AL_STRIDE;
+#define BAR_LDS() do { asm volatile("s_waitcnt lgkmcnt(0)" ::: "memory"); __builtin_amdgcn_s_barrier(); asm volatile("" ::: "memory"); } while (0)
+constexpr int GL_QS = 0, GL_ROW = 528, GL_KT = GL_QS + 64 * GL_ROW, GL_KH = GL_KT + 64 * GL_ROW, GL_KH_STRIDE = 144, GL_AL = GL_KH + 256 * GL_KH_STRIDE, GL_AL_STRIDE = 144,
+              GL_G = GL_AL + 64 * GL_AL_STRIDE, GL_END = GL_G + 1024;
 static_assert(GL_END <= RING_BYTES, "GLA LDS");
 __device__ __forceinline__ void gla_prompt_unit(Frame& F, int l, int u) {
     PHASE_IDS;
-    unsigned char* const ws = TP(unsigned char, 17); float* const outp = TP(float, 16);
+    unsigned char* const ws = TP(unsigned char, 17);
     const int b = u >> 4, h = (u >> 2) & 3, vq = u & 3, w = wave_o, lane = lane_o, l15 = lane & 15, q = lane >> 4, tid = tid_o;
     const bf16* QT = (const bf16*)(ws + WS_QT); const bf16* KT = (const bf16*)(ws + WS_KT); const bf16* KHT = (const bf16*)(ws + WS_KHT); const bf16* VT = (const bf16*)(ws + WS_VT);
     const float* GD = (const float*)(ws + WS_GDEC); float* ORAW = (float*)(ws + WS_ORAW);
@@ -620,21 +630,28 @@
     f32x4 S[16];
 #pragma unroll
     for (int i = 0; i < 16; ++i) S[i] = (f32x4){0.f, 0.f, 0.f, 0.f};
+    v4u rq[4], rk[4], rh[4]; f32x4 rg = (f32x4){0.f, 0.f, 0.f, 0.f}; bf16x8 vfn[2];
+#define GLP_LOAD(CI) do { const int t0n = b * SEQ + 64 * (CI); \
+        _Pragma("unroll") for (int i = 0; i < 4; ++i) { const int p = tid + 512 * i, row = p >> 5, cs = p & 31; \
+            rq[i] = *(const GAS v4u*)(QT + (size_t)(t0n + row) * 1024 + h * 256 + cs * 8); rk[i] = *(const GAS v4u*)(KT + (size_t)(t0n + row) * 1024 + h * 256 + cs * 8); } \
+        _Pragma("unroll") for (int i = 0; i < 4; ++i) { const int p = tid + 512 * i, row = p >> 3, cs = p & 7; \
+            rh[i] = *(const GAS v4u*)(KHT + (size_t)(h * 256 + row) * M + t0n + cs * 8); } \
+        if (tid < 64) rg = *(const GAS f32x4*)(GD + (size_t)(b * 32 + (CI)) * 1024 + h * 256 + 4 * tid); \
+        _Pragma("unroll") for (int s = 0; s < 2; ++s) vfn[s] = *(const GAS bf16x8*)(VT + (size_t)(vcol0 + l15) * M + t0n + 32 * s + 8 * q); } while (0)
+    GLP_LOAD(0);
+#pragma unroll 1
     for (int ci = 0; ci < 32; ++ci) {
         const int t0 = b * SEQ + 64 * ci;
-        __syncthreads();
+        BAR_LDS();
 #pragma unroll
         for (int i = 0; i < 4; ++i) { const int p = tid + 512 * i, row = p >> 5, cs = p & 31;
-            const v4u v = *(const GAS v4u*)(QT + (size_t)(t0 + row) * 1024 + h * 256 + cs * 8);
-            *(LAS v4u*)(lds + GL_QS + row * GL_QS_STRIDE + cs * 16) = v; }
-#pragma unroll
-        for (int i = 0; i < 4; ++i) { const int p = tid + 512 * i, row = p >> 3, cs = p & 7;
-            const v4u v = *(const GAS v4u*)(KHT + (size_t)(h * 256 + row) * M + t0 + cs * 8);
-            *(LAS v4u*)(lds + GL_KH + row * GL_KH_STRIDE + cs * 16) = v; }
-        bf16x8 vf[2];
-#pragma unroll
-        for (int s = 0; s < 2; ++s) vf[s] = *(const GAS bf16x8*)(VT + (size_t)(vcol0 + l15) * M + t0 + 32 * s + 8 * q);
-        __syncthreads();
+            *(LAS v4u*)(lds + GL_QS + row * GL_ROW + cs * 16) = rq[i]; *(LAS v4u*)(lds + GL_KT + row * GL_ROW + cs * 16) = rk[i]; }
+#pragma unroll
+        for (int i = 0; i < 4; ++i) { const int p = tid + 512 * i, row = p >> 3, cs = p & 7; *(LAS v4u*)(lds + GL_KH + row * GL_KH_STRIDE + cs * 16) = rh[i]; }
+        if (tid < 64) *(LAS f32x4*)(lds + GL_G + 16 * tid) = rg;
+        bf16x8 vf[2]; vf[0] = vfn[0]; vf[1] = vfn[1];
+        if (ci + 1 < 32) GLP_LOAD(ci + 1);
+        BAR_LDS();
         {
             const int it = w >> 1;
 #pragma unroll
@@ -642,10 +659,15 @@
                 f32x4 acc = (f32x4){0.f, 0.f, 0.f, 0.f};
                 if (jt <= it) {
 #pragma unroll
-                    for (int s = 0; s < 8; ++s) {
-                        const bf16x8 af = *(const LAS bf16x8*)(lds + GL_QS + (16 * it + l15) * GL_QS_STRIDE + (32 * s + 8 * q) * 2);
-                        const bf16x8 bfr = *(const GAS bf16x8*)(KT + (size_t)(t0 + 16 * jt + l15) * 1024 + h * 256 + 32 * s + 8 * q);
-                        acc = __builtin_amdgcn_mfma_f32_16x16x32_bf16(af, bfr, acc, 0, 0, 0);
+                    for (int sh = 0; sh < 2; ++sh) {
+                        bf16x8 af[4], bfr[4];
+#pragma unroll
+                        for (int s = 0; s < 4; ++s) { af[s] = *(const LAS bf16x8*)(lds + GL_QS + (16 * it + l15) * GL_ROW + (32 * (4 * sh + s) + 8 * q) * 2);
+                            bfr[s] = *(const LAS bf16x8*)(lds + GL_KT + (16 * jt + l15) * GL_ROW + (32 * (4 * sh + s) + 8 * q) * 2); }
+                        __builtin_amdgcn_sched_barrier(0);
+#pragma unroll
+                        for (int s = 0; s < 4; ++s) acc = __builtin_amdgcn_mfma_f32_16x16x32_bf16(af[s], bfr[s], acc, 0, 0, 0);
+                        __builtin_amdgcn_sched_barrier(0);
                     }
                 }
 #pragma unroll
@@ -653,64 +675,91 @@
                     *(LAS bf16*)(lds + GL_AL + i * GL_AL_STRIDE + j * 2) = (bf16)f2bf(v); }
             }
         }
-        __syncthreads();
+        BAR_LDS();
         f32x4 oT[4];
 #pragma unroll
         for (int it = 0; it < 4; ++it) oT[it] = (f32x4){0.f, 0.f, 0.f, 0.f};
-#pragma unroll
-        for (int s = 0; s < 8; ++s) {
-            bf16x8 sf; { const f32x4 x0 = S[2 * s], x1 = S[2 * s + 1]; v4u wv; wv.x = pk2(x0[0], x0[1]); wv.y = pk2(x0[2], x0[3]); wv.z = pk2(x1[0], x1[1]); wv.w = pk2(x1[2], x1[3]); sf = __builtin_bit_cast(bf16x8, wv); }
-#pragma unroll
-            for (int it = 0; it < 4; ++it) {
-                const LAS unsigned char* qp = lds + GL_QS + (16 * it + l15) * GL_QS_STRIDE + (32 * s + 4 * q) * 2;
-                const v2u lo = *(const LAS v2u*)qp, hi = *(const LAS v2u*)(qp + 32);
-                const bf16x8 qf = __builtin_bit_cast(bf16x8, (v4u){lo.x, lo.y, hi.x, hi.y});
-                oT[it] = __builtin_amdgcn_mfma_f32_16x16x32_bf16(sf, qf, oT[it], 0, 0, 0);
+        {
+            v2u qlo[2][4], qhi[2][4];
+#define GLP_QF(buf, s) do { _Pragma("unroll") for (int it = 0; it < 4; ++it) { const LAS unsigned char* qp = lds + GL_QS + (16 * it + l15) * GL_ROW + (32 * (s) + 4 * q) * 2; \
+                qlo[buf][it] = *(const LAS v2u*)qp; qhi[buf][it] = *(const LAS v2u*)(qp + 32); } } while (0)
+            GLP_QF(0, 0);
+#pragma unroll
+            for (int s = 0; s < 8; ++s) {
+                if (s + 1 < 8) GLP_QF((s + 1) & 1, s + 1);
+                __builtin_amdgcn_sched_barrier(0);
+                bf16x8 sf; { const f32x4 x0 = S[2 * s], x1 = S[2 * s + 1]; v4u wv; wv.x = pk2(x0[0], x0[1]); wv.y = pk2(x0[2], x0[3]); wv.z = pk2(x1[0], x1[1]); wv.w = pk2(x1[2], x1[3]); sf = __builtin_bit_cast(bf16x8, wv); }
+#pragma unroll
+                for (int it = 0; it < 4; ++it) {
+                    const bf16x8 qf = __builtin_bit_cast(bf16x8, (v4u){qlo[s & 1][it].x, qlo[s & 1][it].y, qhi[s & 1][it].x, qhi[s & 1][it].y});
+                    oT[it] = __builtin_amdgcn_mfma_f32_16x16x32_bf16(sf, qf, oT[it], 0, 0, 0);
+                }
+                __builtin_amdgcn_sched_barrier(0);
             }
+#undef GLP_QF
         }
-#pragma unroll
-        for (int s = 0; s < 2; ++s)
-#pragma unroll
-            for (int it = 0; it < 4; ++it) {
-                const bf16x8 af = *(const LAS bf16x8*)(lds + GL_AL + (16 * it + l15) * GL_AL_STRIDE + (32 * s + 8 * q) * 2);
-                oT[it] = __builtin_amdgcn_mfma_f32_16x16x32_bf16(vf[s], af, oT[it], 0, 0, 0);
+        {
+            bf16x8 af[2][4];
+#pragma unroll
+            for (int s = 0; s < 2; ++s)
+#pragma unroll
+                for (int it = 0; it < 4; ++it) af[s][it] = *(const LAS bf16x8*)(lds + GL_AL + (16 * it + l15) * GL_AL_STRIDE + (32 * s + 8 * q) * 2);
+            __builtin_amdgcn_sched_barrier(0);
+#pragma unroll
+            for (int s = 0; s < 2; ++s)
+#pragma unroll
+                for (int it = 0; it < 4; ++it) oT[it] = __builtin_amdgcn_mfma_f32_16x16x32_bf16(vf[s], af[s][it], oT[it], 0, 0, 0);
+        }
+#pragma unroll
+        for (int it = 0; it < 4; ++it) *(GAS f32x4*)(ORAW + (size_t)(t0 + 16 * it + l15) * 2048 + vcol0 + 4 * q) = oT[it];
+        {
+            bf16x8 kf[2][2][2]; f32x4 gv[2][2];
+#define GLP_KF(buf, kg) do { _Pragma("unroll") for (int kk = 0; kk < 2; ++kk) { const int kt = 2 * (kg) + kk; gv[buf][kk] = *(const LAS f32x4*)(lds + GL_G + (16 * kt + 4 * q) * 4); \
+                _Pragma("unroll") for (int s = 0; s < 2; ++s) kf[buf][kk][s] = *(const LAS bf16x8*)(lds + GL_KH + (16 * kt + l15) * GL_KH_STRIDE + (32 * s + 8 * q) * 2); } } while (0)
+            GLP_KF(0, 0);
+#pragma unroll
+            for (int kg = 0; kg < 8; ++kg) {
+                if (kg + 1 < 8) GLP_KF((kg + 1) & 1, kg + 1);
+                __builtin_amdgcn_sched_barrier(0);
+#pragma unroll
+                for (int kk = 0; kk < 2; ++kk) { const int kt = 2 * kg + kk;
+                    f32x4 acc = S[kt] * gv[kg & 1][kk];
+#pragma unroll
+                    for (int s = 0; s < 2; ++s) acc = __builtin_amdgcn_mfma_f32_16x16x32_bf16(kf[kg & 1][kk][s], vf[s], acc, 0, 0, 0);
+                    S[kt] = acc; }
+                __builtin_amdgcn_sched_barrier(0);
             }
-#pragma unroll
-        for (int it = 0; it < 4; ++it) *(GAS f32x4*)(ORAW + (size_t)(t0 + 16 * it + l15) * 2048 + vcol0 + 4 * q) = oT[it];
-        const float* gp = GD + (size_t)(b * 32 + ci) * 1024 + h * 256 + 4 * q;
-#pragma unroll
-        for (int kt = 0; kt < 16; ++kt) {
-            const f32x4 gv = *(const GAS f32x4*)(gp + 16 * kt);
-            f32x4 acc = S[kt] * gv;
-#pragma unroll
-            for (int s = 0; s < 2; ++s) {
-                const bf16x8 kf = *(const LAS bf16x8*)(lds + GL_KH + (16 * kt + l15) * GL_KH_STRIDE + (32 * s + 8 * q) * 2);
-                acc = __builtin_amdgcn_mfma_f32_16x16x32_bf16(kf, vf[s], acc, 0, 0, 0);
-            }
-            S[kt] = acc;
+#undef GLP_KF
         }
     }
-    float* NG = outp + O_NGP + ((size_t)((l * NB + b) * GH + h) * DK) * DV;
+#undef GLP_LOAD
+    float* NG = TP(float, 16) + O_NGP + ((size_t)((l * NB + b) * GH + h) * DK) * DV;
 #pragma unroll
     for (int kt = 0; kt < 16; ++kt)
 #pragma unroll
         for (int r = 0; r < 4; ++r) NG[(size_t)(16 * kt + 4 * q + r) * DV + vq * 128 + 16 * w + l15] = S[kt][r];
+    BAR_LDS();
 }
 
 constexpr int GS_REC = 0, GS_REC_STRIDE = 20  , GS_A = 256 * GS_REC_STRIDE * 4, GS_KT = GS_A + 64 * 4, GS_RED = GS_KT + 8 * 257 * 4, GS_END = GS_RED + 4 * 8 * 512 * 4;
 static_assert(GS_END <= RING_BYTES, "GLA sample LDS");
 __device__ __forceinline__ void gla_sample_unit(Frame& F, int l, int u) {
     PHASE_IDS;
-    unsigned char* const ws = TP(unsigned char, 17); float* const outp = TP(float, 16);
+    unsigned char* const ws = TP(unsigned char, 17);
     const int b = u >> 2, h = u & 3, tid = tid_o;
     const bf16* QT = (const bf16*)(ws + WS_QT); const bf16* KT = (const bf16*)(ws + WS_KT); const bf16* KHT = (const bf16*)(ws + WS_KHT); const bf16* VT = (const bf16*)(ws + WS_VT);
     const float* GD = (const float*)(ws + WS_GDEC); float* ORAW = (float*)(ws + WS_ORAW);
-    const float* S0 = TP(const float, 3) + ((size_t)((l * DECB + b) * GH + h) * DK) * DV; float* S1 = outp + O_NGS + ((size_t)((l * DECB + b) * GH + h) * DK) * DV;
+    const float* S0 = TP(const float, 3) + ((size_t)((l * DECB + b) * GH + h) * DK) * DV; float* S1 = TP(float, 16) + O_NGS + ((size_t)((l * DECB + b) * GH + h) * DK) * DV;
     LAS float* rec = (LAS float*)(LDSB + GS_REC);
     LAS float* Am = (LAS float*)(LDSB + GS_A);
     LAS float* kts = (LAS float*)(LDSB + GS_KT);
     LAS float* red = (LAS float*)(LDSB + GS_RED);
     const int row0 = MP + 8 * b;
+    const int c4 = tid & 127, kq = tid >> 7;
+    const GAS f32x4* sp = (const GAS f32x4*)(S0 + (size_t)(64 * kq) * DV) + c4; GAS f32x4* dp = (GAS f32x4*)(S1 + (size_t)(64 * kq) * DV) + c4;
+    f32x4 cur[8], nxt[8];
+#pragma unroll
+    for (int j = 0; j < 8; ++j) cur[j] = __builtin_nontemporal_load(sp + (size_t)j * (DV / 4));
     __syncthreads();
     { const int i = tid >> 6, k4 = (tid & 63) * 4;
       const v2u qw = *(const GAS v2u*)(QT + (size_t)(row0 + i) * 1024 + h * 256 + k4); const v2u kw = *(const GAS v2u*)(KT + (size_t)(row0 + i) * 1024 + h * 256 + k4);
@@ -720,32 +769,39 @@
       LAS float* rp = rec + k * GS_REC_STRIDE + 8;
       rp[0] = pg8::bf_lo(kh.x); rp[1] = pg8::bf_hi(kh.x); rp[2] = pg8::bf_lo(kh.y); rp[3] = pg8::bf_hi(kh.y); rp[4] = pg8::bf_lo(kh.z); rp[5] = pg8::bf_hi(kh.z); rp[6] = pg8::bf_lo(kh.w); rp[7] = pg8::bf_hi(kh.w);
       rp[8] = GD[(size_t)(128 + b) * 1024 + h * 256 + k]; }
+    float vv[8][4];
+#pragma unroll
+    for (int e = 0; e < 4; ++e) { const v4u t = *(const GAS v4u*)(VT + (size_t)(h * 512 + 4 * c4 + e) * M + row0);
+        vv[0][e] = pg8::bf_lo(t.x); vv[1][e] = pg8::bf_hi(t.x); vv[2][e] = pg8::bf_lo(t.y); vv[3][e] = pg8::bf_hi(t.y); vv[4][e] = pg8::bf_lo(t.z); vv[5][e] = pg8::bf_hi(t.z); vv[6][e] = pg8::bf_lo(t.w); vv[7][e] = pg8::bf_hi(t.w); }
     __syncthreads();
     if (tid < 64) { const int i = tid >> 3, j = tid & 7; float s = 0.f;
       if (j <= i) for (int k = 0; k < 256; ++k) s += rec[k * GS_REC_STRIDE + i] * kts[j * 257 + k];
       Am[tid] = s; }
-    const int c4 = tid & 127, kq = tid >> 7;
-    float vv[8][4];
-#pragma unroll
-    for (int e = 0; e < 4; ++e) { const v4u t = *(const GAS v4u*)(VT + (size_t)(h * 512 + 4 * c4 + e) * M + row0);
-        vv[0][e] = pg8::bf_lo(t.x); vv[1][e] = pg8::bf_hi(t.x); vv[2][e] = pg8::bf_lo(t.y); vv[3][e] = pg8::bf_hi(t.y); vv[4][e] = pg8::bf_lo(t.z); vv[5][e] = pg8::bf_hi(t.z); vv[6][e] = pg8::bf_lo(t.w); vv[7][e] = pg8::bf_hi(t.w); }
     f32x4 o[8];
 #pragma unroll
     for (int i = 0; i < 8; ++i) o[i] = (f32x4){0.f, 0.f, 0.f, 0.f};
-    const GAS f32x4* sp = (const GAS f32x4*)(S0 + (size_t)(64 * kq) * DV) + c4; GAS f32x4* dp = (GAS f32x4*)(S1 + (size_t)(64 * kq) * DV) + c4;
-#pragma unroll 4
-    for (int kk = 0; kk < 64; ++kk) {
-        const f32x4 s0 = sp[(size_t)kk * (DV / 4)];
-        const LAS f32x4* rp = (const LAS f32x4*)(rec + (64 * kq + kk) * GS_REC_STRIDE);
-        const f32x4 q0 = rp[0], q1 = rp[1], k0 = rp[2], k1 = rp[3]; const float g = rec[(64 * kq + kk) * GS_REC_STRIDE + 16];
-        f32x4 sn = s0 * g;
-#pragma unroll
-        for (int j = 0; j < 4; ++j) { const f32x4 v = (f32x4){vv[j][0], vv[j][1], vv[j][2], vv[j][3]}; sn += v * k0[j]; }
-#pragma unroll
-        for (int j = 0; j < 4; ++j) { const f32x4 v = (f32x4){vv[4 + j][0], vv[4 + j][1], vv[4 + j][2], vv[4 + j][3]}; sn += v * k1[j]; }
-#pragma unroll
-        for (int i = 0; i < 4; ++i) { o[i] += s0 * q0[i]; o[4 + i] += s0 * q1[i]; }
-        dp[(size_t)kk * (DV / 4)] = sn;
+#pragma unroll 1
+    for (int kb = 0; kb < 8; ++kb) {
+        if (kb + 1 < 8) {
+#pragma unroll
+            for (int j = 0; j < 8; ++j) nxt[j] = __builtin_nontemporal_load(sp + (size_t)(8 * (kb + 1) + j) * (DV / 4));
+        }
+#pragma unroll
+        for (int j = 0; j < 8; ++j) {
+            const int kk = 8 * kb + j; const f32x4 s0 = cur[j];
+            const LAS f32x4* rp = (const LAS f32x4*)(rec + (64 * kq + kk) * GS_REC_STRIDE);
+            const f32x4 q0 = rp[0], q1 = rp[1], k0 = rp[2], k1 = rp[3]; const float g = rec[(64 * kq + kk) * GS_REC_STRIDE + 16];
+            f32x4 sn = s0 * g;
+#pragma unroll
+            for (int jj = 0; jj < 4; ++jj) { const f32x4 v = (f32x4){vv[jj][0], vv[jj][1], vv[jj][2], vv[jj][3]}; sn += v * k0[jj]; }
+#pragma unroll
+            for (int jj = 0; jj < 4; ++jj) { const f32x4 v = (f32x4){vv[4 + jj][0], vv[4 + jj][1], vv[4 + jj][2], vv[4 + jj][3]}; sn += v * k1[jj]; }
+#pragma unroll
+            for (int i = 0; i < 4; ++i) { o[i] += s0 * q0[i]; o[4 + i] += s0 * q1[i]; }
+            __builtin_nontemporal_store(sn, dp + (size_t)kk * (DV / 4));
+        }
+#pragma unroll
+        for (int j = 0; j < 8; ++j) cur[j] = nxt[j];
     }
 #pragma unroll
     for (int i = 0; i < 8; ++i) *(LAS f32x4*)(red + ((kq * 8 + i) * 512 + 4 * c4)) = o[i];
@@ -753,11 +809,8 @@
 #pragma unroll
     for (int rr = 0; rr < 2; ++rr) { const int idx = tid + 512 * rr, i = idx >> 7, cg = idx & 127;
         f32x4 acc = *(const LAS f32x4*)(red + ((0 * 8 + i) * 512 + 4 * cg)) + *(const LAS f32x4*)(red + ((1 * 8 + i) * 512 + 4 * cg)) + *(const LAS f32x4*)(red + ((2 * 8 + i) * 512 + 4 * cg)) + *(const LAS f32x4*)(red + ((3 * 8 + i) * 512 + 4 * cg));
-        for (int j = 0; j <= i; ++j) { const float aij = Am[i * 8 + j];
-            f32x4 vj;
-#pragma unroll
-            for (int e = 0; e < 4; ++e) vj[e] = bf2f(VT[(size_t)(h * 512 + 4 * cg + e) * M + row0 + j]);
-            acc += vj * aij; }
+#pragma unroll
+        for (int j = 0; j < 8; ++j) { const float aij = (j <= i) ? Am[i * 8 + j] : 0.f; acc += (f32x4){vv[j][0], vv[j][1], vv[j][2], vv[j][3]} * aij; }
         *(GAS f32x4*)(ORAW + (size_t)(row0 + i) * 2048 + h * 512 + 4 * cg) = acc; }
 }
 
@@ -784,6 +837,42 @@
 }
 
 constexpr int N_PHASES = 27;
+#ifndef REP_P0
+#define REP_P0 1
+#endif
+#ifndef REP_FFI
+#define REP_FFI 1
+#endif
+#ifndef REP_FFO
+#define REP_FFO 1
+#endif
+#ifndef REP_LN
+#define REP_LN 1
+#endif
+#ifndef REP_MIXIN
+#define REP_MIXIN 1
+#endif
+#ifndef REP_PRE
+#define REP_PRE 1
+#endif
+#ifndef REP_GLA
+#define REP_GLA 1
+#endif
+#ifndef REP_POST
+#define REP_POST 1
+#endif
+#ifndef REP_GLAP
+#define REP_GLAP 1
+#endif
+#ifndef REP_GLAS
+#define REP_GLAS 1
+#endif
+#ifndef REP_GO
+#define REP_GO 1
+#endif
+#ifndef REP_WO
+#define REP_WO 1
+#endif
 #define WSP(T, off) ((T*)(TP(unsigned char, 17) + (off)))
 __global__ void __launch_bounds__(NWAVES * 64, 2) mega_fwd(Args args) {
     Frame F;
@@ -799,17 +888,20 @@
     __syncthreads();
     if (hi - lo > 1) (void)xcd_barrier_post(WSP(unsigned, WS_CTL) + CW_BAR, (volatile LAS unsigned*)(LDSB + MISC_OFF) + 8);
 #define IN(k) (lo <= (k) && (k) < hi)
+#define GRIDBAR() do { XcdBarrier bar_; bar_.bar = WSP(unsigned, WS_CTL) + CW_BAR; bar_.x = xb_xcc_id(); bar_.st = (volatile LAS unsigned*)(LDSB + MISC_OFF) + 8; xcd_barrier(bar_); } while (0)
+#define REPEAT(n) _Pragma("unroll 1") for (int rep_ = 0; rep_ < (n); ++rep_)
+#define REPBAR() do { if (rep_) GRIDBAR(); } while (0)
 #define SEAM(k) do { if (IN(k) && IN((k) + 1)) { XcdBarrier bar_; bar_.bar = WSP(unsigned, WS_CTL) + CW_BAR; bar_.x = xb_xcc_id(); bar_.st = (volatile LAS unsigned*)(LDSB + MISC_OFF) + 8; xcd_barrier(bar_); } } while (0)
     int ph = 0;
 #ifndef SKIP_P0
-    if (IN(ph)) { p0_prologue(F); }
+    if (IN(ph)) REPEAT(REP_P0) { REPBAR(); p0_prologue(F); }
 #endif
     SEAM(ph); ++ph;
 #pragma unroll 1
     for (int l = 0; l < 2; ++l) {
 #pragma unroll 1
         for (int f = 0; f < 2; ++f) {
-            if (IN(ph)) {
+            if (IN(ph)) REPEAT(REP_FFI) { REPBAR();
 #ifndef SKIP_FFI
                 pg8::Gemm g{WSP(const bf16, WS_XB), WSP(const bf16, WS_WFI + (size_t)(l * 2 + f) * SZ_WFI), M, FF2, D, D, D, 31, 0};
                 pg8::StaticOrder S; S.init(M, FF2, GRID, BID);
@@ -817,7 +909,7 @@
                 pg8::gemm_phase<pg8::EpiSwiGLU, pg8::StaticOrder>(LDSB, g, S, E);
 #endif
             } SEAM(ph); ++ph;
-            if (IN(ph)) {
+            if (IN(ph)) REPEAT(REP_FFO) { REPBAR();
 #ifndef SKIP_FFO
                 pg8::Gemm g{WSP(const bf16, WS_ACT), WSP(const bf16, WS_WFO + (size_t)(l * 2 + f) * SZ_WFO), M, D, FF, FF, FF, 31, 0};
                 pg8::StaticOrder S; S.init(M, D, GRID, BID);
@@ -826,14 +918,14 @@
                 pg8::gemm_phase<pg8::EpiResid, pg8::StaticOrder>(LDSB, g, S, E);
 #endif
             } SEAM(ph); ++ph;
-            if (IN(ph)) {
+            if (IN(ph)) REPEAT(REP_LN) { REPBAR();
 #ifndef SKIP_LN
                 const int idx = (f == 0) ? 0 : 2; const bool fin = (l == 1 && f == 1);
                 ln_phase(F, WSP(const float, WS_Y), TP(const float, 4) + (size_t)(l * 3 + idx) * D, TP(const float, 5) + (size_t)(l * 3 + idx) * D, fin ? TP(float, 16) + O_Y : WSP(float, WS_XF), fin ? nullptr : WSP(bf16, WS_XB));
 #endif
             } SEAM(ph); ++ph;
             if (f == 0) {
-                if (IN(ph)) {
+                if (IN(ph)) REPEAT(REP_MIXIN) { REPBAR();
 #ifndef SKIP_UQKA
                     { pg8::Gemm g{WSP(const bf16, WS_XB), WSP(const bf16, WS_WUQKA + (size_t)l * SZ_WUQKA), M, 3328, D, D, D, 31, 0};
                       pg8::StaticOrder S; S.init(M, 3328, GRID, BID);
@@ -854,17 +946,18 @@
 #endif
                 } SEAM(ph); ++ph;
 #ifndef SKIP_PRE
-                if (IN(ph)) { prepass_phase(F, l); }
+                if (IN(ph)) REPEAT(REP_PRE) { REPBAR(); prepass_phase(F, l); }
 #endif
                 SEAM(ph); ++ph;
-                if (IN(ph)) {
+                if (IN(ph)) REPEAT(REP_GLA) { REPBAR();
 #ifndef SKIP_GLAP
-                    if (BID < 64) gla_prompt_unit(F, l, BID);
+                    if (BID < 64) { _Pragma("unroll 1") for (int rp_ = 0; rp_ < REP_GLAP; ++rp_) gla_prompt_unit(F, l, BID); }
 #endif
                     LAS unsigned* qslot = (LAS unsigned*)(LDSB + LDSCTL_OFF);
+                    _Pragma("unroll 1") for (int rs_ = 0; rs_ < REP_GLAS; ++rs_)
                     for (;;) {
                         __syncthreads();
-                        if (TID == 0) qslot[0] = __hip_atomic_fetch_add(WSP(unsigned, WS_CTL) + CW_QUEUE + 64 * l, 1u, RLX_AGENT);
+                        if (TID == 0) qslot[0] = __hip_atomic_fetch_add(WSP(unsigned, WS_CTL) + CW_QUEUE + 64 * (l + 2 * rep_ + 4 * rs_), 1u, RLX_AGENT);
                         __syncthreads();
                         const unsigned u = ((volatile LAS unsigned*)qslot)[0];
                         if (u >= 512u) break;
@@ -873,7 +966,7 @@
 #endif
                     }
                 } SEAM(ph); ++ph;
-                if (IN(ph)) {
+                if (IN(ph)) REPEAT(REP_POST) { REPBAR();
 #ifndef SKIP_POSTN
                     postnorm_phase(F, l);
 #endif
@@ -886,7 +979,7 @@
                     pg8::gemm_phase<pg8::EpiPool, pg8::StaticOrder>(LDSB, g, S, E);
 #endif
                 } SEAM(ph); ++ph;
-                if (IN(ph)) {
+                if (IN(ph)) REPEAT(REP_GO) { REPBAR();
 #ifndef SKIP_GO
                     pg8::Gemm g{WSP(const bf16, WS_OG), WSP(const bf16, WS_WGO + (size_t)l * SZ_WSQ), M, D, D, D, D, 31, 0};
                     pg8::StaticOrder S; S.init(M, D, GRID, BID);
@@ -894,7 +987,7 @@
                     pg8::gemm_phase<pg8::EpiMerge, pg8::StaticOrder>(LDSB, g, S, E);
 #endif
                 } SEAM(ph); ++ph;
-                if (IN(ph)) {
+                if (IN(ph)) REPEAT(REP_WO) { REPBAR();
 #ifndef SKIP_WO
                     pg8::Gemm g{WSP(const bf16, WS_MG), WSP(const bf16, WS_WO + (size_t)l * SZ_WSQ), M, D, D, D, D, 31, 0};
                     pg8::StaticOrder S; S.init(M, D, GRID, BID);
```

After: 5.129 ms. 12.1% less time.
